# Optimization experiments

Measured on AMD Instinct MI355X. Metric: run time of the kernel, lower is better.

The kernel has to match this reference:

```python
"""Hybrid autoregressive decoder trunk with parallel head groups (Hymba-style integration).

Each of the DEPTH layers is one pre-RMSNorm mixer sub-layer:
  h = RMSNorm(x);  p = h @ W_in            (one combined input projection)
  p -> [ z | RWKV-7 group | mLSTM group | MLA group | differential-attention group ]
  y = concat(beta_A*A, beta_B*B, beta_C*C, beta_D*D) * silu(z)
  x = x + y @ W_out                         (one output projection)
Every mixer is causal (position t reads positions <= t).
Inputs: x (BATCH, SEQ, D_MODEL) float32 and per-layer parameters stacked on a leading DEPTH
axis (the RWKV-7 value-residual LoRA exists only for layers 1..DEPTH-1).
Output: (BATCH, SEQ, D_MODEL).
"""
import math
import jax
import jax.numpy as jnp
from jax import lax
import numpy as np

D_MODEL = 2048
BATCH = 4
SEQ = 4096
DEPTH = 2

D_MIX = D_MODEL
N_GROUPS = 4
GROUP_W = D_MIX // N_GROUPS
ROPE_THETA = 500000.0
NORM_EPS = 1e-6
Q_BLOCK = 128

RW_HEAD = 64
RW_HEADS = GROUP_W // RW_HEAD
RW_DECAY_LORA = 32
RW_A_LORA = 32
RW_V_LORA = 32
RW_GN_EPS = 64e-5
RW_COLS = 3 * GROUP_W + RW_DECAY_LORA + RW_A_LORA

ML_HEADS = 4
ML_HEAD = GROUP_W // ML_HEADS
ML_CONV = 4
ML_CHUNK = 64
ML_COLS = 4 * GROUP_W + 2 * ML_HEADS

MLA_HEADS = 4
MLA_V = GROUP_W // MLA_HEADS
MLA_NOPE = 128
MLA_ROPE = 64
MLA_QK = MLA_NOPE + MLA_ROPE
MLA_Q_LORA = 384
MLA_KV_LORA = 256
MLA_COLS = MLA_Q_LORA + MLA_KV_LORA + MLA_ROPE

DA_HEADS = 4
DA_V = GROUP_W // DA_HEADS
DA_QK = DA_V // 2
DA_ROT = DA_QK // 4
DA_COLS = 3 * GROUP_W

IN_WIDTHS = (D_MIX, RW_COLS, ML_COLS, MLA_COLS, DA_COLS)
N_IN = sum(IN_WIDTHS)


def _split(a, widths):
    idx = [int(i) for i in np.cumsum(widths)[:-1]]
    return jnp.split(a, idx, axis=-1)


def rms_norm(x, g, eps=NORM_EPS):
    xf = x.astype(jnp.float32)
    return xf * lax.rsqrt(jnp.mean(xf * xf, -1, keepdims=True) + eps) * g.astype(jnp.float32)


def rope_tables(T, rot_dim):
    inv = ROPE_THETA ** (-jnp.arange(0, rot_dim, 2, dtype=jnp.float32) / rot_dim)
    ang = jnp.arange(T, dtype=jnp.float32)[:, None] * inv[None, :]
    return jnp.cos(ang), jnp.sin(ang)


def apply_rope(x, cos, sin):
    half = x.shape[-1] // 2
    extra = x.ndim - 3
    c = cos.reshape((cos.shape[0],) + (1,) * extra + (half,))
    s = sin.reshape((sin.shape[0],) + (1,) * extra + (half,))
    x1, x2 = x[..., :half], x[..., half:]
    return jnp.concatenate([x1 * c - x2 * s, x2 * c + x1 * s], axis=-1)


def _token_shift(p, mu):
    prev = jnp.pad(p, ((0, 0), (1, 0), (0, 0)))[:, :-1]
    return p + (prev - p) * mu


def _causal_dwconv(x, w, b):
    K, C = w.shape
    out = lax.conv_general_dilated(x, w.astype(x.dtype)[:, None, :], window_strides=(1,),
                                   padding=[(K - 1, 0)], dimension_numbers=('NWC', 'WIO', 'NWC'),
                                   feature_group_count=C)
    return out + b.astype(x.dtype)


def causal_attention_blocks(q, k, v, coeffs, scale):
    B, T, H, M, dk = q.shape
    nb = T // Q_BLOCK
    qb = jnp.moveaxis(q.astype(jnp.float32).reshape(B, nb, Q_BLOCK, H, M, dk), 1, 0)
    kf = k.astype(jnp.float32)
    vf = v.astype(jnp.float32)
    kpos = jnp.arange(T)
    neg = jnp.finfo(jnp.float32).min

    def one_block(args):
        q_blk, start = args
        qpos = start + jnp.arange(Q_BLOCK)
        s = jnp.einsum('bqhmd,bkhmd->bhmqk', q_blk, kf) * scale
        s = jnp.where(kpos[None, :] <= qpos[:, None], s, neg)
        p = jax.nn.softmax(s, axis=-1)
        attn = jnp.einsum('m,bhmqk->bhqk', coeffs, p)
        return jnp.einsum('bhqk,bkhv->bqhv', attn, vf)

    out = lax.map(one_block, (qb, jnp.arange(nb) * Q_BLOCK))
    return jnp.moveaxis(out, 0, 1).reshape(B, T, H, v.shape[-1])


def _group_norm(y, w, b, eps):
    H, N = y.shape[-2:]
    mu = jnp.mean(y, -1, keepdims=True)
    var = jnp.mean(jnp.square(y - mu), -1, keepdims=True)
    return (y - mu) * lax.rsqrt(var + eps) * w.reshape(H, N) + b.reshape(H, N)


def _wkv7_scan(r, w, k, v, kk, a):
    B, T, H, N = r.shape

    def step(S, inp):
        r_t, w_t, k_t, v_t, kk_t, a_t = inp
        sa = jnp.einsum('bhvk,bhk->bhv', S, -kk_t)
        S = S * w_t[:, :, None, :] + sa[..., None] * (kk_t * a_t)[:, :, None, :] + v_t[..., None] * k_t[:, :, None, :]
        return S, jnp.einsum('bhvk,bhk->bhv', S, r_t)

    xs = tuple(jnp.moveaxis(t, 1, 0) for t in (r, w, k, v, kk, a))
    _, y = lax.scan(step, jnp.zeros((B, H, N, N), jnp.float32), xs)
    return jnp.moveaxis(y, 0, 1)


def rwkv7_group(p, v_first, mu, w0, w_up, a0, a_up, v_res, k_k, k_a, r_k, ln_w, ln_b):
    B, T, _ = p.shape
    p = _token_shift(p.astype(jnp.float32), mu)
    r, k, v, wd, ad = _split(p, (GROUP_W, GROUP_W, GROUP_W, RW_DECAY_LORA, RW_A_LORA))
    decay = jnp.exp(-jnp.exp(-jax.nn.softplus(-(w0 + jnp.tanh(wd) @ w_up)) - 0.5))
    a = jax.nn.sigmoid(a0 + ad @ a_up)
    if v_res is None:
        v_first = v
    else:
        v0, v_dn, v_up = v_res
        v = v + (v_first - v) * jax.nn.sigmoid(v0 + (v @ v_dn) @ v_up)

    def hd(t):
        return t.reshape(B, T, RW_HEADS, RW_HEAD)

    kk = hd(k * k_k)
    kk = kk / jnp.maximum(jnp.sqrt(jnp.sum(kk * kk, -1, keepdims=True)), 1e-12)
    k = k * (1.0 + (a - 1.0) * k_a)
    r, k, v, decay, a = hd(r), hd(k), hd(v), hd(decay), hd(a)
    y = _wkv7_scan(r, decay, k, v, kk, a)
    y = _group_norm(y, ln_w, ln_b, RW_GN_EPS) + jnp.sum(r * k * r_k, -1, keepdims=True) * v
    return y.reshape(B, T, GROUP_W), v_first


def _mlstm_chunkwise(q, k, v, i_pre, log_f):
    B, H, T, dk = q.shape
    dv = v.shape[-1]
    L = ML_CHUNK
    NC = T // L
    q = q.reshape(B, H, NC, L, dk)
    k = k.reshape(B, H, NC, L, dk)
    v = v.reshape(B, H, NC, L, dv)
    ig = i_pre.reshape(B, H, NC, L)
    b = jnp.cumsum(log_f.reshape(B, H, NC, L), axis=-1)
    b_last = b[..., -1]
    g = b_last[..., None] - b + ig
    g_max = jnp.max(g, axis=-1)
    wgt = jnp.exp(g - g_max[..., None])
    C_chunk = jnp.einsum('bhcs,bhcsv,bhcsk->bhcvk', wgt, v, k)
    n_chunk = jnp.einsum('bhcs,bhcsk->bhck', wgt, k)

    def step(carry, inp):
        C, n, m = carry
        bl, gm, Cc, nc = inp
        m_new = jnp.maximum(bl + m, gm)
        a_old = jnp.exp(bl + m - m_new)
        a_new = jnp.exp(gm - m_new)
        C_new = a_old[..., None, None] * C + a_new[..., None, None] * Cc
        n_new = a_old[..., None] * n + a_new[..., None] * nc
        return (C_new, n_new, m_new), (C, n, m)

    init = (jnp.zeros((B, H, dv, dk), jnp.float32), jnp.zeros((B, H, dk), jnp.float32),
            jnp.zeros((B, H), jnp.float32))
    xs = (jnp.moveaxis(b_last, 2, 0), jnp.moveaxis(g_max, 2, 0),
          jnp.moveaxis(C_chunk, 2, 0), jnp.moveaxis(n_chunk, 2, 0))
    _, (C_prev, n_prev, m_prev) = lax.scan(step, init, xs)
    C_prev = jnp.moveaxis(C_prev, 0, 2)
    n_prev = jnp.moveaxis(n_prev, 0, 2)
    m_prev = jnp.moveaxis(m_prev, 0, 2)

    mask = jnp.tril(jnp.ones((L, L), dtype=bool))
    D = b[..., :, None] - b[..., None, :] + ig[..., None, :]
    D = jnp.where(mask, D, -jnp.inf)
    inter_log = b + m_prev[..., None]
    m_j = jnp.maximum(inter_log, jnp.max(D, axis=-1))
    s = jnp.einsum('bhcjd,bhcsd->bhcjs', q, k) * jnp.exp(D - m_j[..., None])
    inter_w = jnp.exp(inter_log - m_j)
    num = jnp.einsum('bhcjs,bhcsv->bhcjv', s, v) + inter_w[..., None] * jnp.einsum('bhcvk,bhcjk->bhcjv', C_prev, q)
    den = jnp.sum(s, axis=-1) + inter_w * jnp.einsum('bhck,bhcjk->bhcj', n_prev, q)
    h = num / jnp.maximum(jnp.abs(den), jnp.exp(-m_j))[..., None]
    return h.reshape(B, H, T, dv)


def mlstm_group(p, conv_w, conv_b, i_b, f_b, norm_g):
    B, T, _ = p.shape
    qk, v, o, ig, fg = _split(p.astype(jnp.float32), (2 * GROUP_W, GROUP_W, GROUP_W, ML_HEADS, ML_HEADS))
    qk = jax.nn.silu(_causal_dwconv(qk, conv_w, conv_b))
    q, k = _split(qk, (GROUP_W, GROUP_W))

    def hd(t):
        return t.reshape(B, T, ML_HEADS, ML_HEAD).transpose(0, 2, 1, 3)

    i_pre = jnp.transpose(ig + i_b, (0, 2, 1))
    log_f = jnp.transpose(jax.nn.log_sigmoid(fg + f_b), (0, 2, 1))
    h = _mlstm_chunkwise(hd(q), hd(k) * ML_HEAD ** -0.5, hd(v), i_pre, log_f)
    h = rms_norm(h.transpose(0, 2, 1, 3), norm_g.reshape(ML_HEADS, ML_HEAD))
    h = jax.nn.sigmoid(o).reshape(B, T, ML_HEADS, ML_HEAD) * h
    return h.reshape(B, T, GROUP_W)


def mla_group(p, cos, sin, q_norm_g, kv_norm_g, w_q_b, w_kv_b, q_g, k_g):
    B, T, _ = p.shape
    q_lat, kv_lat, k_pe = _split(p.astype(jnp.float32), (MLA_Q_LORA, MLA_KV_LORA, MLA_ROPE))
    q = (rms_norm(q_lat, q_norm_g) @ w_q_b).reshape(B, T, MLA_HEADS, MLA_QK)
    kv = (rms_norm(kv_lat, kv_norm_g) @ w_kv_b).reshape(B, T, MLA_HEADS, MLA_NOPE + MLA_V)
    k_nope, v = kv[..., :MLA_NOPE], kv[..., MLA_NOPE:]
    k = jnp.concatenate([k_nope, jnp.broadcast_to(k_pe[:, :, None, :], (B, T, MLA_HEADS, MLA_ROPE))], -1)
    q = rms_norm(q, q_g)
    k = rms_norm(k, k_g)
    q = jnp.concatenate([q[..., :MLA_NOPE], apply_rope(q[..., MLA_NOPE:], cos, sin)], -1)
    k = jnp.concatenate([k[..., :MLA_NOPE], apply_rope(k[..., MLA_NOPE:], cos, sin)], -1)
    o = causal_attention_blocks(q[:, :, :, None, :], k[:, :, :, None, :], v,
                                jnp.ones((1,), jnp.float32), MLA_QK ** -0.5)
    return o.reshape(B, T, GROUP_W)


def diff_attn_group(p, layer, cos, sin, q_g, k_g, lq1, lk1, lq2, lk2, sub_g):
    B, T, _ = p.shape
    q, k, v = _split(p.astype(jnp.float32), (GROUP_W, GROUP_W, GROUP_W))
    q = rms_norm(q.reshape(B, T, DA_HEADS, 2, DA_QK), q_g)
    k = rms_norm(k.reshape(B, T, DA_HEADS, 2, DA_QK), k_g)
    q = jnp.concatenate([apply_rope(q[..., :DA_ROT], cos, sin), q[..., DA_ROT:]], -1)
    k = jnp.concatenate([apply_rope(k[..., :DA_ROT], cos, sin), k[..., DA_ROT:]], -1)
    v = v.reshape(B, T, DA_HEADS, DA_V)
    lam_init = 0.8 - 0.6 * math.exp(-0.3 * layer)
    lam = (jnp.exp(jnp.sum(lq1.astype(jnp.float32) * lk1.astype(jnp.float32)))
           - jnp.exp(jnp.sum(lq2.astype(jnp.float32) * lk2.astype(jnp.float32))) + lam_init)
    coeffs = jnp.stack([jnp.ones((), jnp.float32), -lam])
    o = causal_attention_blocks(q, k, v, coeffs, DA_QK ** -0.5)
    o = rms_norm(o, sub_g) * (1.0 - lam_init)
    return o.reshape(B, T, GROUP_W)


def setup_inputs(seed: int = 0) -> dict:
    key = jax.random.key(seed)
    ks = iter(jax.random.split(key, 48))
    f32 = jnp.float32
    L = DEPTH
    G = GROUP_W

    def nrm(shape, scale):
        return scale * jax.random.normal(next(ks), shape, f32)

    def gain(shape):
        return 1.0 + nrm(shape, 0.02)

    return {
        'x': jax.random.normal(next(ks), (BATCH, SEQ, D_MODEL), f32),
        'norm_g': gain((L, D_MODEL)),
        'w_in': nrm((L, D_MODEL, N_IN), D_MODEL ** -0.5),
        'w_out': nrm((L, D_MIX, D_MODEL), D_MIX ** -0.5),
        'branch_beta': gain((L, N_GROUPS)),
        'rw_mu': jax.random.uniform(next(ks), (L, RW_COLS), f32),
        'rw_w0': jax.random.uniform(next(ks), (L, G), f32, -6.0, 1.0),
        'rw_w_up': nrm((L, RW_DECAY_LORA, G), 0.1 * RW_DECAY_LORA ** -0.5),
        'rw_a0': nrm((L, G), 0.1),
        'rw_a_up': nrm((L, RW_A_LORA, G), 0.1 * RW_A_LORA ** -0.5),
        'rw_v0': 1.0 + nrm((L - 1, G), 0.1),
        'rw_v_dn': nrm((L - 1, G, RW_V_LORA), G ** -0.5),
        'rw_v_up': nrm((L - 1, RW_V_LORA, G), 0.1 * RW_V_LORA ** -0.5),
        'rw_k_k': 0.85 + nrm((L, G), 0.05),
        'rw_k_a': 1.0 + nrm((L, G), 0.05),
        'rw_r_k': nrm((L, RW_HEADS, RW_HEAD), 0.1),
        'rw_ln_w': gain((L, G)),
        'rw_ln_b': nrm((L, G), 0.02),
        'ml_conv_w': nrm((L, ML_CONV, 2 * G), ML_CONV ** -0.5),
        'ml_conv_b': nrm((L, 2 * G), 0.02),
        'ml_i_b': nrm((L, ML_HEADS), 0.1),
        'ml_f_b': jax.random.uniform(next(ks), (L, ML_HEADS), f32, 3.0, 6.0),
        'ml_norm_g': gain((L, G)),
        'mla_q_norm_g': gain((L, MLA_Q_LORA)),
        'mla_kv_norm_g': gain((L, MLA_KV_LORA)),
        'mla_w_q_b': nrm((L, MLA_Q_LORA, MLA_HEADS * MLA_QK), MLA_Q_LORA ** -0.5),
        'mla_w_kv_b': nrm((L, MLA_KV_LORA, MLA_HEADS * (MLA_NOPE + MLA_V)), MLA_KV_LORA ** -0.5),
        'mla_q_g': gain((L, MLA_QK)),
        'mla_k_g': gain((L, MLA_QK)),
        'da_q_g': gain((L, DA_QK)),
        'da_k_g': gain((L, DA_QK)),
        'da_lq1': nrm((L, DA_QK), 0.1),
        'da_lk1': nrm((L, DA_QK), 0.1),
        'da_lq2': nrm((L, DA_QK), 0.1),
        'da_lk2': nrm((L, DA_QK), 0.1),
        'da_sub_g': gain((L, DA_V)),
    }


def reference(x, norm_g, w_in, w_out, branch_beta, rw_mu, rw_w0, rw_w_up, rw_a0, rw_a_up,
              rw_v0, rw_v_dn, rw_v_up, rw_k_k, rw_k_a, rw_r_k, rw_ln_w, rw_ln_b,
              ml_conv_w, ml_conv_b, ml_i_b, ml_f_b, ml_norm_g,
              mla_q_norm_g, mla_kv_norm_g, mla_w_q_b, mla_w_kv_b, mla_q_g, mla_k_g,
              da_q_g, da_k_g, da_lq1, da_lk1, da_lq2, da_lk2, da_sub_g):
    T = x.shape[1]
    cos_mla, sin_mla = rope_tables(T, MLA_ROPE)
    cos_da, sin_da = rope_tables(T, DA_ROT)
    v_first = None
    for l in range(DEPTH):
        h = rms_norm(x, norm_g[l]).astype(x.dtype)
        p = h @ w_in[l]
        z, p_rw, p_ml, p_mla, p_da = _split(p, IN_WIDTHS)
        v_res = None if l == 0 else (rw_v0[l - 1], rw_v_dn[l - 1], rw_v_up[l - 1])
        y_rw, v_first = rwkv7_group(p_rw, v_first, rw_mu[l], rw_w0[l], rw_w_up[l], rw_a0[l], rw_a_up[l],
                                    v_res, rw_k_k[l], rw_k_a[l], rw_r_k[l], rw_ln_w[l], rw_ln_b[l])
        y_ml = mlstm_group(p_ml, ml_conv_w[l], ml_conv_b[l], ml_i_b[l], ml_f_b[l], ml_norm_g[l])
        y_mla = mla_group(p_mla, cos_mla, sin_mla, mla_q_norm_g[l], mla_kv_norm_g[l],
                          mla_w_q_b[l], mla_w_kv_b[l], mla_q_g[l], mla_k_g[l])
        y_da = diff_attn_group(p_da, l, cos_da, sin_da, da_q_g[l], da_k_g[l],
                               da_lq1[l], da_lk1[l], da_lq2[l], da_lk2[l], da_sub_g[l])
        beta = branch_beta[l].astype(jnp.float32)
        y = jnp.concatenate([beta[0] * y_rw, beta[1] * y_ml, beta[2] * y_mla, beta[3] * y_da], axis=-1)
        y = y * jax.nn.silu(z.astype(jnp.float32))
        x = x + (y.astype(x.dtype) @ w_out[l]).astype(x.dtype)
    return x
```

## Files before the change

kernel.hip:

```cpp
#include <hip/hip_runtime.h>
#include <hip/hip_cooperative_groups.h>
#include <cstdio>
#include <cstdint>
namespace cg = cooperative_groups;

typedef unsigned short bf16_t;
typedef short bf16x8 __attribute__((ext_vector_type(8)));
typedef float f32x4 __attribute__((ext_vector_type(4)));
typedef float f32x16 __attribute__((ext_vector_type(16)));
typedef unsigned u32x4 __attribute__((ext_vector_type(4)));
typedef unsigned u32x2 __attribute__((ext_vector_type(2)));
#define LAS __attribute__((address_space(3)))

constexpr int NTOK = 16384, DM = 2048, TT = 4096, NBATCH = 4, NP = 7936, NIN = 7944;
constexpr int C_Z = 0, C_RWR = 2048, C_RWK = 2560, C_RWV = 3072, C_RWWD = 3584;
constexpr int C_MLQ = 3648, C_MLK = 4160, C_MLV = 4672, C_MLO = 5184;
constexpr int C_QLAT = 5696, C_KVLAT = 6080, C_KPE = 6336;
constexpr int C_DAQ = 6400, C_DAK = 6912, C_DAV = 7424;
constexpr int Y_RW = 0, Y_ML = 512, Y_MLA = 1024, Y_DA = 1536;
constexpr int GATE_COL = 5696;

constexpr size_t MiB = 1u << 20;
constexpr size_t WS_CTL = 0;
__host__ __device__ constexpr size_t WS_WIN(int l) { return (1 + 31 * (size_t)l) * MiB; }
__host__ __device__ constexpr size_t WS_WOUT(int l) { return (63 + 8 * (size_t)l) * MiB; }
__host__ __device__ constexpr size_t WS_WQ(int l) { return 79 * MiB + (size_t)l * 655360; }
__host__ __device__ constexpr size_t WS_WKV(int l) { return 79 * MiB + 2 * 655360 + (size_t)l * 524288; }
__host__ __device__ constexpr size_t WS_WG(int l) { return 79 * MiB + 2 * 655360 + 2 * 524288 + (size_t)l * 65536; }
constexpr size_t WS_ROPE = 81 * MiB + 524288;
constexpr size_t WS_RSTD = 83 * MiB;
constexpr size_t WS_VDNT = 83 * MiB + 131072;
constexpr size_t WS_GATES = 83 * MiB + 524288;
constexpr size_t WS_VL = 84 * MiB;
constexpr size_t WS_XB = 86 * MiB;
constexpr size_t WS_P = 150 * MiB;
constexpr size_t WS_QRAW = 398 * MiB;
constexpr size_t WS_KVRAW = 422 * MiB;
constexpr size_t WS_KMLA = 454 * MiB;
constexpr size_t WS_VFIRST = 478 * MiB;
constexpr size_t WS_BV = 494 * MiB;
constexpr size_t WS_END = 510 * MiB;

struct Params { const float* in[36]; float* out; unsigned char* ws; };

__device__ __forceinline__ float bf2f(bf16_t v) { return __uint_as_float((unsigned)v << 16); }
__device__ __forceinline__ unsigned f2bf(float f) { unsigned u = __float_as_uint(f); return (u + 0x7fffu + ((u >> 16) & 1u)) >> 16; }
__device__ __forceinline__ unsigned pk2(float lo, float hi) { return f2bf(lo) | (f2bf(hi) << 16); }
__device__ __forceinline__ float dpp_sel(float v, const int sel) {
    const int x = __builtin_bit_cast(int, v); int r;
    if (sel == 0) r = __builtin_amdgcn_update_dpp(0, x, 0xB1, 0xF, 0xF, true);
    else if (sel == 1) r = __builtin_amdgcn_update_dpp(0, x, 0x4E, 0xF, 0xF, true);
    else if (sel == 2) r = __builtin_amdgcn_update_dpp(0, x, 0x141, 0xF, 0xF, true);
    else r = __builtin_amdgcn_update_dpp(0, x, 0x140, 0xF, 0xF, true);
    return __builtin_bit_cast(float, r);
}
__device__ __forceinline__ float wave_sum(float v) {
    v += dpp_sel(v, 0); v += dpp_sel(v, 1); v += dpp_sel(v, 2); v += dpp_sel(v, 3);
    const int x = __builtin_bit_cast(int, v);
    const float s0 = __builtin_bit_cast(float, __builtin_amdgcn_readlane(x, 0)), s1 = __builtin_bit_cast(float, __builtin_amdgcn_readlane(x, 16));
    const float s2 = __builtin_bit_cast(float, __builtin_amdgcn_readlane(x, 32)), s3 = __builtin_bit_cast(float, __builtin_amdgcn_readlane(x, 48));
    return (s0 + s1) + (s2 + s3);
}
__device__ __forceinline__ float xor32_get(float v) { int l_; asm volatile("v_mbcnt_lo_u32_b32 %0, -1, 0\n\tv_mbcnt_hi_u32_b32 %0, -1, %0" : "=v"(l_));
    return __builtin_bit_cast(float, __builtin_amdgcn_ds_bpermute((l_ ^ 32) << 2, __builtin_bit_cast(int, v))); }
__device__ __forceinline__ float xor32_sum(float v) { return v + xor32_get(v); }
__device__ __forceinline__ float xor32_max(float v) { return fmaxf(v, xor32_get(v)); }
__device__ __forceinline__ float xor32_max_fast(float v) { float a = v, b; asm volatile("s_nop 1\n\tv_mov_b32 %1, %0\n\ts_nop 1\n\tv_permlane32_swap_b32 %0, %1\n\ts_nop 1" : "+v"(a), "=&v"(b)); return fmaxf(a, b); }
__device__ __forceinline__ float scan_sum64(float v) {
#define SC_STEP(ctrl, rm) v += __builtin_bit_cast(float, __builtin_amdgcn_update_dpp(0, __builtin_bit_cast(int, v), ctrl, rm, 0xF, false))
    SC_STEP(0x111, 0xF); SC_STEP(0x112, 0xF); SC_STEP(0x114, 0xF); SC_STEP(0x118, 0xF); SC_STEP(0x142, 0xA); SC_STEP(0x143, 0xC);
#undef SC_STEP
    return v;
}
__device__ __forceinline__ float scan_max64(float v) {
    const int ninf = (int)0xff800000u;
#define SC_STEP(ctrl, rm) v = fmaxf(v, __builtin_bit_cast(float, __builtin_amdgcn_update_dpp(ninf, __builtin_bit_cast(int, v), ctrl, rm, 0xF, false)))
    SC_STEP(0x111, 0xF); SC_STEP(0x112, 0xF); SC_STEP(0x114, 0xF); SC_STEP(0x118, 0xF); SC_STEP(0x142, 0xA); SC_STEP(0x143, 0xC);
#undef SC_STEP
    return v;
}
__device__ __forceinline__ float lane63(float v) { return __builtin_bit_cast(float, __builtin_amdgcn_readlane(__builtin_bit_cast(int, v), 63)); }
__device__ __forceinline__ float softplusf_(float x) { return x > 20.f ? x : log1pf(expf(x)); }
#define LDS_WAIT() asm volatile("s_waitcnt lgkmcnt(0)" ::: "memory")
#define LDS_BARRIER() do { asm volatile("s_waitcnt lgkmcnt(0)" ::: "memory"); __builtin_amdgcn_s_barrier(); asm volatile("" ::: "memory"); } while (0)
__device__ __forceinline__ int lane_id_opaque() { int l; asm volatile("v_mbcnt_lo_u32_b32 %0, -1, 0\n\tv_mbcnt_hi_u32_b32 %0, -1, %0" : "=v"(l)); return l; }
#define PHASE_TID(wid) ((wid) * 64 + lane_id_opaque())
#define OPAQUE_S(x) asm volatile("" : "+s"(x))

__device__ __forceinline__ void sincos_d(double x, double& s, double& c) {
    const double k = rint(x * 0.6366197723675814);
    double r = fma(-k, 1.5707963267948966, x); r = fma(-k, 6.123233995736766e-17, r);
    const int q = (int)((long long)k) & 3;
    const double r2 = r * r;
    const double sp = r * (1.0 + r2 * (-1.0 / 6 + r2 * (1.0 / 120 + r2 * (-1.0 / 5040 + r2 * (1.0 / 362880 + r2 * (-1.0 / 39916800 + r2 * (1.0 / 6227020800.0)))))));
    const double cp = 1.0 + r2 * (-0.5 + r2 * (1.0 / 24 + r2 * (-1.0 / 720 + r2 * (1.0 / 40320 + r2 * (-1.0 / 3628800 + r2 * (1.0 / 479001600.0 + r2 * (-1.0 / 87178291200.0)))))));
    if (q == 0) { s = sp; c = cp; } else if (q == 1) { s = cp; c = -sp; } else if (q == 2) { s = -sp; c = -cp; } else { s = -cp; c = sp; }
}
__device__ __forceinline__ float inv_mla(int i) {
    const float t[32] = {1.000000000e+00f, 6.636012793e-01f, 4.403665960e-01f, 2.922278047e-01f, 1.939227432e-01f, 1.286873668e-01f, 8.539710194e-02f, 5.666962266e-02f, 3.760603070e-02f, 2.495540865e-02f, 1.656043902e-02f, 1.098952908e-02f, 7.292664610e-03f, 4.839421250e-03f, 3.211445874e-03f, 2.131119603e-03f, 1.414213562e-03f, 9.384738514e-04f, 6.227723788e-04f, 4.132725589e-04f, 2.742481884e-04f, 1.819914323e-04f, 1.207697351e-04f, 8.014294872e-05f, 5.318296098e-05f, 3.529227615e-05f, 2.341999971e-05f, 1.554154005e-05f, 1.031338616e-05f, 6.843975370e-06f, 4.541670478e-06f, 3.013858077e-06f};
    float r = t[0];
#pragma unroll
    for (int j = 1; j < 32; ++j) r = (i == j) ? t[j] : r;
    return r;
}
__device__ __forceinline__ float inv_da(int i) {
    const float t[8] = {1.000000000e+00f, 1.939227432e-01f, 3.760603070e-02f, 7.292664610e-03f, 1.414213562e-03f, 2.742481884e-04f, 5.318296098e-05f, 1.031338616e-05f};
    float r = t[0];
#pragma unroll
    for (int j = 1; j < 8; ++j) r = (i == j) ? t[j] : r;
    return r;
}

namespace pg8 {
constexpr int BM = 256, BK = 64, HALF = 128, HTB = HALF * BK * 2, STAGE_BYTES = 8 * HTB, NXCD = 8, WGM = 8;
__host__ __device__ __forceinline__ int lds_byte(int r, int c) { const int st = (r >> 4) * 2 + (c >> 5), rr = r & 15, cc = c & 31, ob = rr * 64 + cc * 2; return st * 1024 + (ob ^ (((ob >> 9) & 1) << 5)); }
__host__ __device__ __forceinline__ void stage_rc(int b, int& R, int& C) { const int st = b / 1024, sb = b % 1024, swz = sb ^ (((sb >> 9) & 1) << 5); R = (st >> 1) * 16 + swz / 64; C = (st & 1) * 32 + (swz % 64) / 2; }
__host__ __device__ __forceinline__ int perm32(int rho) { const int n = rho >> 4, i = rho & 15; return 8 * (i >> 2) + 4 * n + (i & 3); }
struct Unit { int pm, pn; };
struct Gemm { const bf16_t* A; const bf16_t* Bt; int M, N, K, lda; };
struct StaticOrder {
    int nM, nN, nwg, G, c;
    __host__ __device__ void init(int M, int N, int G_, int c_) { nM = M / BM; nN = N / BM; nwg = nM * nN; G = G_; c = c_; }
    __host__ __device__ bool next(int i, Unit& u) const {
        const long L = (long)i * G + c; if (L >= nwg) return false;
        int wgid = (int)L; { const int q = nwg / NXCD, r = nwg % NXCD, xcd = wgid % NXCD, off = wgid / NXCD; wgid = (xcd < r ? xcd * (q + 1) : r * (q + 1) + (xcd - r) * q) + off; }
        const int nig = WGM * nN, gid = wgid / nig, fm = gid * WGM, gsz = (nM - fm) < WGM ? (nM - fm) : WGM;
        u.pm = fm + ((wgid % nig) % gsz); u.pn = (wgid % nig) / gsz; return true;
    }
};
__device__ __forceinline__ unsigned cvt_pk_bf16(float lo, float hi) { unsigned r; asm volatile("v_cvt_pk_bf16_f32 %0, %1, %2" : "=v"(r) : "v"(lo), "v"(hi)); return r; }

struct EpiRowScaleBf16 {
    static constexpr bool PERM = true;
    bf16_t* O; const float* rs; int ldc; int pad;
    __device__ __forceinline__ void operator()(const f32x4 (&acc)[2][2][4][2], const Unit& u, int wr, int wc, int fr, int fq) const {
        const int row0 = u.pm * BM + wr * 64 + fr, col0 = u.pn * BM + wc * 32 + 8 * fq;
#pragma unroll
        for (int ai = 0; ai < 2; ++ai)
#pragma unroll
            for (int m = 0; m < 4; ++m) {
                const int row = row0 + ai * HALF + m * 16; const float sc = rs ? rs[row] : 1.f; bf16_t* rowp = O + (size_t)row * ldc + col0;
#pragma unroll
                for (int bj = 0; bj < 2; ++bj) { f32x4 v0 = acc[ai][bj][m][0] * sc, v1 = acc[ai][bj][m][1] * sc;
                    u32x4 w; w.x = cvt_pk_bf16(v0[0], v0[1]); w.y = cvt_pk_bf16(v0[2], v0[3]); w.z = cvt_pk_bf16(v1[0], v1[1]); w.w = cvt_pk_bf16(v1[2], v1[3]);
                    *(u32x4*)(rowp + bj * HALF) = w; } }
    }
};
struct EpiResidual {
    static constexpr bool PERM = false;
    const float* base; float* out; int ldc; int pad;
    __device__ __forceinline__ void operator()(const f32x4 (&acc)[2][2][4][2], const Unit& u, int wr, int wc, int fr, int fq) const {
        const int col0 = u.pn * BM + wc * 32 + 4 * fq;
#pragma unroll
        for (int ai = 0; ai < 2; ++ai)
#pragma unroll
            for (int m = 0; m < 4; ++m) { const size_t off = (size_t)(u.pm * BM + ai * HALF + wr * 64 + m * 16 + fr) * ldc + col0;
#pragma unroll
                for (int bj = 0; bj < 2; ++bj)
#pragma unroll
                    for (int n = 0; n < 2; ++n) { const f32x4 bs = *(const f32x4*)(base + off + bj * HALF + n * 16); *(f32x4*)(out + off + bj * HALF + n * 16) = bs + acc[ai][bj][m][n]; } }
    }
};

template <class Epi, class Sched, bool ALIGN_EPI>
__device__ __forceinline__ void gemm_phase(LAS unsigned char* lds, const Gemm g, const Sched& S, const Epi& E, const int wid) {
    const int tid = PHASE_TID(wid);
    const int lane = tid & 63, wr = wid >> 2, wc = wid & 3, fr = lane & 15, fq = lane >> 4;
    const int K = g.K, nt = K / BK, lda = g.lda;
    unsigned voffA[2], voffB[2];
#pragma unroll
    for (int i = 0; i < 2; ++i) { int R, C; stage_rc(tid * 16 + i * 8192, R, C); const int Rb = Epi::PERM ? ((R & ~31) + perm32(R & 31)) : R;
        voffA[i] = (unsigned)(R * lda + C) * 2u; voffB[i] = (unsigned)(Rb * K + C) * 2u; }
    const size_t kstep = (size_t)(BK * 2);
    const size_t hstepA = (size_t)HALF * lda * 2, hstepB = (size_t)HALF * K * 2;
    const size_t tstepA = 2 * hstepA, tstepB = 2 * hstepB;
    const unsigned ldsw = (unsigned)wid * 1024u;
    const int aoff = lds_byte(wr * 64 + fr, fq * 8), boff = lds_byte(wc * 32 + fr, fq * 8);
#define PG8_SA(b, h) (((b) * 2 + (h)) * HTB)
#define PG8_SB(b, h) ((4 + (b) * 2 + (h)) * HTB)
#define PG8_STAGE(bufoff, gbase, voff) do { _Pragma("unroll") for (int _i = 0; _i < 2; ++_i) \
        __builtin_amdgcn_global_load_lds((const unsigned*)((const char*)(gbase) + (voff)[_i]), (LAS unsigned*)(lds + (bufoff) + ldsw + _i * 8192), 16, 0, 0); } while (0)
#define PG8_LDA(dst, b, h) do { _Pragma("unroll") for (int m = 0; m < 4; ++m) _Pragma("unroll") for (int k = 0; k < 2; ++k) dst[m][k] = *(const LAS bf16x8*)(lds + PG8_SA(b, h) + aoff + m * 2048 + k * 1024); } while (0)
#define PG8_LDB(dst, b, h) do { _Pragma("unroll") for (int n = 0; n < 2; ++n) _Pragma("unroll") for (int k = 0; k < 2; ++k) dst[n][k] = *(const LAS bf16x8*)(lds + PG8_SB(b, h) + boff + n * 2048 + k * 1024); } while (0)
#define PG8_MMA(ai, bj, At, Bt) do { __builtin_amdgcn_s_setprio(1); _Pragma("unroll") for (int m = 0; m < 4; ++m) _Pragma("unroll") for (int n = 0; n < 2; ++n) _Pragma("unroll") for (int k = 0; k < 2; ++k) \
        acc[ai][bj][m][n] = __builtin_amdgcn_mfma_f32_16x16x32_bf16(Bt[n][k], At[m][k], acc[ai][bj][m][n], 0, 0, 0); __builtin_amdgcn_s_setprio(0); } while (0)
#define PG8_WAIT_V(n) asm volatile("s_waitcnt vmcnt(" #n ")" ::: "memory")
#define PG8_WAIT_L(n) asm volatile("s_waitcnt lgkmcnt(" #n ")" ::: "memory")
#define PG8_BAR __builtin_amdgcn_s_barrier()
#define PG8_SCHED __builtin_amdgcn_sched_barrier(0)
    Unit cur, nxt; int ui = 0;
    if (!S.next(0, cur)) return;
    f32x4 acc[2][2][4][2];
#pragma unroll
    for (int a = 0; a < 2; ++a)
#pragma unroll
        for (int b = 0; b < 2; ++b)
#pragma unroll
            for (int m = 0; m < 4; ++m)
#pragma unroll
                for (int n = 0; n < 2; ++n) acc[a][b][m][n] = (f32x4){0.f, 0.f, 0.f, 0.f};
    bf16x8 At[4][2], B0[2][2], B1[2][2];
    const char* cA = (const char*)g.A + (size_t)cur.pm * tstepA; const char* cB = (const char*)g.Bt + (size_t)cur.pn * tstepB;
    PG8_STAGE(PG8_SB(0, 0), cB, voffB); PG8_STAGE(PG8_SB(0, 1), cB + hstepB, voffB); PG8_STAGE(PG8_SA(0, 0), cA, voffA); PG8_STAGE(PG8_SA(0, 1), cA + hstepA, voffA);
    if (wr == 1) PG8_BAR;
    PG8_WAIT_V(2); PG8_BAR;
    PG8_STAGE(PG8_SB(1, 0), cB + kstep, voffB); PG8_STAGE(PG8_SA(1, 0), cA + kstep, voffA); PG8_STAGE(PG8_SB(1, 1), cB + hstepB + kstep, voffB);
    PG8_WAIT_V(6); PG8_BAR;
    for (;;) {
        const bool has_next = S.next(ui + 1, nxt);
        const char* nA = has_next ? (const char*)g.A + (size_t)nxt.pm * tstepA : cA; const char* nB = has_next ? (const char*)g.Bt + (size_t)nxt.pn * tstepB : cB;
        for (int t = 0; t < nt; t += 2) {
            const bool last = (t == nt - 2);
            const char* a1 = cA + (size_t)(t + 1) * kstep;
            const char* a2 = last ? nA : cA + (size_t)(t + 2) * kstep; const char* b2 = last ? nB : cB + (size_t)(t + 2) * kstep;
            const char* a3 = a2 + kstep; const char* b3 = b2 + kstep;
            PG8_LDB(B0, 0, 0); PG8_LDB(B1, 0, 1); PG8_SCHED; PG8_LDA(At, 0, 0); PG8_STAGE(PG8_SA(1, 1), a1 + hstepA, voffA);
            PG8_WAIT_V(8); PG8_WAIT_L(0); PG8_BAR; PG8_MMA(0, 0, At, B0); PG8_MMA(0, 1, At, B1); PG8_BAR; PG8_SCHED;
            PG8_LDA(At, 0, 1); PG8_STAGE(PG8_SB(0, 0), b2, voffB); PG8_STAGE(PG8_SB(0, 1), b2 + hstepB, voffB); PG8_STAGE(PG8_SA(0, 0), a2, voffA);
            PG8_WAIT_V(8); PG8_WAIT_L(0); PG8_BAR; PG8_MMA(1, 0, At, B0); PG8_MMA(1, 1, At, B1); PG8_BAR; PG8_SCHED;
            PG8_LDB(B0, 1, 0); PG8_LDB(B1, 1, 1); PG8_SCHED; PG8_LDA(At, 1, 0); PG8_STAGE(PG8_SA(0, 1), a2 + hstepA, voffA);
            PG8_WAIT_V(8); PG8_WAIT_L(0); PG8_BAR; PG8_MMA(0, 0, At, B0); PG8_MMA(0, 1, At, B1); PG8_BAR; PG8_SCHED;
            PG8_LDA(At, 1, 1); PG8_STAGE(PG8_SB(1, 0), b3, voffB); PG8_STAGE(PG8_SB(1, 1), b3 + hstepB, voffB); PG8_STAGE(PG8_SA(1, 0), a3, voffA);
            PG8_WAIT_V(8); PG8_WAIT_L(0); PG8_BAR; PG8_MMA(1, 0, At, B0); PG8_MMA(1, 1, At, B1); PG8_BAR; PG8_SCHED;
        }
        if constexpr (ALIGN_EPI) { if (wr == 0) PG8_BAR; }
        E(acc, cur, wr, wc, fr, fq);
        if (!has_next) break;
#pragma unroll
        for (int a = 0; a < 2; ++a)
#pragma unroll
            for (int b = 0; b < 2; ++b)
#pragma unroll
                for (int m = 0; m < 4; ++m)
#pragma unroll
                    for (int n = 0; n < 2; ++n) acc[a][b][m][n] = (f32x4){0.f, 0.f, 0.f, 0.f};
        cur = nxt; cA = nA; cB = nB; ++ui;
        if constexpr (ALIGN_EPI) { if (wr == 1) PG8_BAR; }
    }
    PG8_WAIT_V(0);
    if constexpr (!ALIGN_EPI) { if (wr == 0) PG8_BAR; }
    PG8_BAR;
#undef PG8_SA
#undef PG8_SB
#undef PG8_STAGE
#undef PG8_LDA
#undef PG8_LDB
#undef PG8_MMA
#undef PG8_WAIT_V
#undef PG8_WAIT_L
#undef PG8_BAR
#undef PG8_SCHED
}
}

__device__ __forceinline__ void tr_item(const float* __restrict__ W, int ldw, int k0, int nsrc0, const float* __restrict__ g, bf16_t* WT, int K, int ndst0, LAS float* scr, int lane) {
    const int c4 = lane & 7, r8 = lane >> 3;
    f32x4 v[8];
#pragma unroll
    for (int i = 0; i < 8; ++i) v[i] = *(const f32x4*)(W + (size_t)(k0 + r8 + 8 * i) * ldw + nsrc0 + 4 * c4);
    f32x4 g0 = {1.f, 1.f, 1.f, 1.f}, g1 = g0;
    if (g) { g0 = *(const f32x4*)(g + k0 + 8 * c4); g1 = *(const f32x4*)(g + k0 + 8 * c4 + 4); }
#pragma unroll
    for (int i = 0; i < 8; ++i) *(LAS f32x4*)(scr + (r8 + 8 * i) * 36 + 4 * c4) = v[i];
    LDS_WAIT();
    const int c = lane & 7;
#pragma unroll
    for (int j = 0; j < 4; ++j) { const int n = (lane >> 3) + 8 * j; const LAS float* s = scr + (8 * c) * 36 + n;
        u32x4 o; o.x = pk2(s[0 * 36] * g0[0], s[1 * 36] * g0[1]); o.y = pk2(s[2 * 36] * g0[2], s[3 * 36] * g0[3]); o.z = pk2(s[4 * 36] * g1[0], s[5 * 36] * g1[1]); o.w = pk2(s[6 * 36] * g1[2], s[7 * 36] * g1[3]);
        *(u32x4*)(WT + (size_t)(ndst0 + n) * K + k0 + 8 * c) = o; }
    LDS_WAIT();
}

__device__ __forceinline__ void prologue_phase(const Params& P, LAS unsigned char* lds, const int wid) {
    const int tid = PHASE_TID(wid), lane = tid & 63, wave = wid, nw = blockDim.x >> 6;
    const int gw = blockIdx.x * nw + wave, NGW = gridDim.x * nw;
    LAS float* scr = (LAS float*)lds + wave * (64 * 36);
    constexpr int I_IN = 32 * (NP / 32), I_OUT = 32 * (DM / 32), I_Q = 6 * 24, I_KV = 4 * 32, I_L = I_IN + I_OUT + I_Q + I_KV;
    for (int it = gw; it < 2 * I_L; it += NGW) {
        const int l = it / I_L; int r = it % I_L;
        unsigned char* ws = P.ws;
        if (r < I_IN) { const int nb = r % (NP / 32), kb = r / (NP / 32), n0 = nb * 32; const int ns = n0 >= GATE_COL ? n0 + 8 : n0;
            tr_item(P.in[2] + (size_t)l * DM * NIN, NIN, kb * 64, ns, P.in[1] + l * DM, (bf16_t*)(ws + WS_WIN(l)), DM, n0, scr, lane); continue; }
        r -= I_IN;
        if (r < I_OUT) { const int nb = r % (DM / 32), kb = r / (DM / 32);
            tr_item(P.in[3] + (size_t)l * DM * DM, DM, kb * 64, nb * 32, nullptr, (bf16_t*)(ws + WS_WOUT(l)), DM, nb * 32, scr, lane); continue; }
        r -= I_OUT;
        if (r < I_Q) { const int nb = r % 24, kb = r / 24;
            tr_item(P.in[25] + (size_t)l * 384 * 768, 768, kb * 64, nb * 32, P.in[23] + l * 384, (bf16_t*)(ws + WS_WQ(l)), 384, nb * 32, scr, lane); continue; }
        r -= I_Q;
        { const int nb = r % 32, kb = r / 32;
            tr_item(P.in[26] + (size_t)l * 256 * 1024, 1024, kb * 64, nb * 32, P.in[24] + l * 256, (bf16_t*)(ws + WS_WKV(l)), 256, nb * 32, scr, lane); }
    }
    const int gt = blockIdx.x * blockDim.x + tid, NGT = gridDim.x * blockDim.x;
    for (int i = gt; i < 2 * 8 * DM; i += NGT) { const int l = i / (8 * DM), j = (i / DM) % 8, k = i % DM;
        ((float*)(P.ws + WS_WG(l)))[j * DM + k] = P.in[1][l * DM + k] * P.in[2][(size_t)l * DM * NIN + (size_t)k * NIN + GATE_COL + j]; }
    for (int i = gt; i < 32 * 512; i += NGT) { const int j = i >> 9, c = i & 511; ((bf16_t*)(P.ws + WS_VDNT))[i] = (bf16_t)f2bf(P.in[11][c * 32 + j]); }
    float* rope = (float*)(P.ws + WS_ROPE);
    for (int i = gt; i < TT * 32; i += NGT) { const int t = i >> 5, j = i & 31; const float ang = (float)t * inv_mla(j); double s, c; sincos_d((double)ang, s, c); rope[i] = (float)c; rope[TT * 32 + i] = (float)s; }
    for (int i = gt; i < TT * 8; i += NGT) { const int t = i >> 3, j = i & 7; const float ang = (float)t * inv_da(j); double s, c; sincos_d((double)ang, s, c); rope[2 * TT * 32 + i] = (float)c; rope[2 * TT * 32 + TT * 8 + i] = (float)s; }
}

__device__ __forceinline__ void p1_phase(const Params& P, int l, LAS unsigned char* lds, const int wid) {
    const int tid = PHASE_TID(wid), lane = tid & 63, wave = wid, nw = blockDim.x >> 6;
    const int gw = blockIdx.x * nw + wave, NGW = gridDim.x * nw;
    const float* x = l == 0 ? P.in[0] : P.out;
    bf16_t* xb = (bf16_t*)(P.ws + WS_XB); float* rstd = (float*)(P.ws + WS_RSTD); float* gates = (float*)(P.ws + WS_GATES);
    { const f32x4* wg = (const f32x4*)(P.ws + WS_WG(l)); LAS f32x4* wl = (LAS f32x4*)lds;
#pragma unroll
      for (int i = 0; i < 8; ++i) wl[tid + 512 * i] = wg[tid + 512 * i]; }
    __syncthreads();
    const LAS f32x4* wl = (const LAS f32x4*)lds + lane;
    f32x4 v[8], nx[8];
    if (gw < NTOK) { const f32x4* xr = (const f32x4*)(x + (size_t)gw * DM);
#pragma unroll
        for (int j = 0; j < 8; ++j) nx[j] = xr[lane + 64 * j]; }
    for (int row = gw; row < NTOK; row += NGW) {
        float ss = 0.f;
#pragma unroll
        for (int j = 0; j < 8; ++j) { v[j] = nx[j]; ss += v[j][0] * v[j][0] + v[j][1] * v[j][1] + v[j][2] * v[j][2] + v[j][3] * v[j][3]; }
        if (row + NGW < NTOK) { const f32x4* xr = (const f32x4*)(x + (size_t)(row + NGW) * DM);
#pragma unroll
            for (int j = 0; j < 8; ++j) nx[j] = xr[lane + 64 * j]; }
        ss = wave_sum(ss);
        const float rs = rsqrtf(ss * (1.0f / DM) + 1e-6f);
#pragma unroll
        for (int j = 0; j < 8; ++j) { u32x2 o; o.x = pk2(v[j][0], v[j][1]); o.y = pk2(v[j][2], v[j][3]); *(u32x2*)(xb + (size_t)row * DM + 4 * (lane + 64 * j)) = o; }
        float gv = 0.f;
#pragma unroll 2
        for (int g = 0; g < 8; ++g) { float d = 0.f;
#pragma unroll
            for (int j = 0; j < 8; ++j) { const f32x4 ww = wl[g * 512 + 64 * j]; d += v[j][0] * ww[0] + v[j][1] * ww[1] + v[j][2] * ww[2] + v[j][3] * ww[3]; }
            d = wave_sum(d); if (lane == g) gv = d * rs; }
        if (lane < 8) gates[row * 8 + lane] = gv;
        if (lane == 0) rstd[row] = rs;
    }
    __syncthreads();
}

__device__ __forceinline__ float dppx(float v, const int sel) {
    const int x = __builtin_bit_cast(int, v); int r;
    if (sel == 0) r = __builtin_amdgcn_update_dpp(0, x, 0xB1, 0xF, 0xF, true);
    else if (sel == 1) r = __builtin_amdgcn_update_dpp(0, x, 0x4E, 0xF, 0xF, true);
    else if (sel == 2) r = __builtin_amdgcn_update_dpp(0, x, 0x141, 0xF, 0xF, true);
    else r = __builtin_amdgcn_update_dpp(0, x, 0x140, 0xF, 0xF, true);
    return __builtin_bit_cast(float, r);
}
__device__ __forceinline__ float sum4(float v) { v += dppx(v, 0); v += dppx(v, 1); return v; }
__device__ __forceinline__ float sum8(float v) { v = sum4(v); v += dppx(v, 2); return v; }
__device__ __forceinline__ float sum16(float v) { v = sum8(v); v += dppx(v, 3); return v; }
__device__ __forceinline__ float sum64(float v) {
    v = sum16(v); const int x = __builtin_bit_cast(int, v);
    const float s0 = __builtin_bit_cast(float, __builtin_amdgcn_readlane(x, 0)), s1 = __builtin_bit_cast(float, __builtin_amdgcn_readlane(x, 16));
    const float s2 = __builtin_bit_cast(float, __builtin_amdgcn_readlane(x, 32)), s3 = __builtin_bit_cast(float, __builtin_amdgcn_readlane(x, 48));
    return (s0 + s1) + (s2 + s3);
}
__device__ __forceinline__ float blo(unsigned w) { return __uint_as_float(w << 16); }
__device__ __forceinline__ float bhi(unsigned w) { return __uint_as_float(w & 0xffff0000u); }

__device__ __forceinline__ void vl_phase(const Params& P, const int wid, const int bid, const int G) {
    const int tid = PHASE_TID(wid);
    const int lane = tid & 63, r32 = lane & 31, hh = lane >> 5, nw = blockDim.x >> 6;
    const bf16_t* p = (const bf16_t*)(P.ws + WS_P); const bf16_t* vdt = (const bf16_t*)(P.ws + WS_VDNT); bf16_t* vlb = (bf16_t*)(P.ws + WS_VL);
    const float* mu = P.in[5] + 1 * 1600 + 1024;
    for (int tile = bid * nw + wid; tile < NTOK / 32; tile += G * nw) {
        const int tok = tile * 32 + r32, t = tok % TT;
        const bf16_t* cur = p + (size_t)tok * NP + C_RWV + 8 * hh;
        f32x16 acc;
#pragma unroll
        for (int r = 0; r < 16; ++r) acc[r] = 0.f;
#pragma unroll 4
        for (int ks = 0; ks < 32; ++ks) {
            const u32x4 c4 = *(const u32x4*)(cur + 16 * ks); u32x4 p4 = *(const u32x4*)(cur + 16 * ks - (t > 0 ? NP : 0));
            if (t == 0) p4 = (u32x4){0u, 0u, 0u, 0u};
            const f32x4 m0 = *(const f32x4*)(mu + 16 * ks + 8 * hh), m1 = *(const f32x4*)(mu + 16 * ks + 8 * hh + 4);
            u32x4 w;
            { const float a0 = blo(c4.x), a1 = bhi(c4.x), a2 = blo(c4.y), a3 = bhi(c4.y), b0 = blo(p4.x), b1 = bhi(p4.x), b2 = blo(p4.y), b3 = bhi(p4.y);
              w.x = pk2(a0 + (b0 - a0) * m0[0], a1 + (b1 - a1) * m0[1]); w.y = pk2(a2 + (b2 - a2) * m0[2], a3 + (b3 - a3) * m0[3]); }
            { const float a0 = blo(c4.z), a1 = bhi(c4.z), a2 = blo(c4.w), a3 = bhi(c4.w), b0 = blo(p4.z), b1 = bhi(p4.z), b2 = blo(p4.w), b3 = bhi(p4.w);
              w.z = pk2(a0 + (b0 - a0) * m1[0], a1 + (b1 - a1) * m1[1]); w.w = pk2(a2 + (b2 - a2) * m1[2], a3 + (b3 - a3) * m1[3]); }
            const bf16x8 bfrag = *(const bf16x8*)(vdt + (size_t)r32 * 512 + 16 * ks + 8 * hh);
            acc = __builtin_amdgcn_mfma_f32_32x32x16_bf16(__builtin_bit_cast(bf16x8, w), bfrag, acc, 0, 0, 0);
        }
#pragma unroll
        for (int r = 0; r < 16; ++r) vlb[(size_t)(tile * 32 + (r & 3) + 8 * (r >> 2) + 4 * hh) * 32 + r32] = (bf16_t)f2bf(acc[r]);
    }
}

struct MRaw { unsigned ql[3], kl[2]; u32x2 qw[3], kw[3]; u32x4 v; };
__device__ __forceinline__ void mla_load(MRaw& R, const Params& P, const int tok, const int lane) {
    const int hd = lane >> 4, d0 = 12 * (lane & 15);
    const bf16_t* prow = (const bf16_t*)(P.ws + WS_P) + (size_t)tok * NP;
    const unsigned* ql = (const unsigned*)(prow + C_QLAT) + 3 * lane; const unsigned* kl = (const unsigned*)(prow + C_KVLAT) + 2 * lane;
#pragma unroll
    for (int j = 0; j < 3; ++j) R.ql[j] = ql[j];
#pragma unroll
    for (int j = 0; j < 2; ++j) R.kl[j] = kl[j];
    const u32x2* qrow = (const u32x2*)((const bf16_t*)(P.ws + WS_QRAW) + (size_t)tok * 768 + 192 * hd + d0);
#pragma unroll
    for (int j = 0; j < 3; ++j) R.qw[j] = qrow[j];
    const bf16_t* kvr = (const bf16_t*)(P.ws + WS_KVRAW) + (size_t)tok * 1024 + 256 * hd;
#pragma unroll
    for (int j = 0; j < 3; ++j) { const int d = d0 + 4 * j; const bf16_t* src = d < 128 ? kvr + d : prow + (C_KPE - 128) + d; R.kw[j] = *(const u32x2*)src; }
    R.v = *(const u32x4*)(kvr + 128 + 8 * (lane & 15));
}
__device__ __forceinline__ void mla_proc2(MRaw& RA, MRaw& RB, const Params& P, const int tokA, const int tokB, const int nextA, const int nextB, const int lane, LAS float* sq, LAS float* sk, const float (&gq)[12], const float (&gk)[12]) {
    const int hd = lane >> 4, d0 = 12 * (lane & 15);
    f32x4 cs[2][3], sn[2][3];
#pragma unroll
    for (int t = 0; t < 2; ++t) { const int tk = (t ? tokB : tokA) % TT; const float* cosm = (const float*)(P.ws + WS_ROPE) + tk * 32; const float* sinm = cosm + TT * 32;
#pragma unroll
        for (int k = 0; k < 3; ++k) { const int i = (d0 + 4 * k) & 31; cs[t][k] = *(const f32x4*)(cosm + i); sn[t][k] = *(const f32x4*)(sinm + i); } }
    float xq[2][12], xk[2][12], rskv[2];
#pragma unroll
    for (int t = 0; t < 2; ++t) { const MRaw& R = t ? RB : RA;
        float s1 = 0.f, s2 = 0.f;
#pragma unroll
        for (int j = 0; j < 3; ++j) s1 += blo(R.ql[j]) * blo(R.ql[j]) + bhi(R.ql[j]) * bhi(R.ql[j]);
#pragma unroll
        for (int j = 0; j < 2; ++j) s2 += blo(R.kl[j]) * blo(R.kl[j]) + bhi(R.kl[j]) * bhi(R.kl[j]);
        const float rsq = rsqrtf(sum64(s1) * (1.0f / 384.f) + 1e-6f); rskv[t] = rsqrtf(sum64(s2) * (1.0f / 256.f) + 1e-6f);
        float ssq = 0.f, ssk = 0.f;
#pragma unroll
        for (int j = 0; j < 3; ++j) { xq[t][4 * j] = blo(R.qw[j].x) * rsq; xq[t][4 * j + 1] = bhi(R.qw[j].x) * rsq; xq[t][4 * j + 2] = blo(R.qw[j].y) * rsq; xq[t][4 * j + 3] = bhi(R.qw[j].y) * rsq; }
#pragma unroll
        for (int j = 0; j < 12; ++j) { const int d = d0 + j; const unsigned w_ = (j & 2) ? R.kw[j >> 2].y : R.kw[j >> 2].x; xk[t][j] = ((j & 1) ? bhi(w_) : blo(w_)) * (d < 128 ? rskv[t] : 1.0f); ssq += xq[t][j] * xq[t][j]; ssk += xk[t][j] * xk[t][j]; }
        const float rnq = rsqrtf(sum16(ssq) * (1.0f / 192.f) + 1e-6f), rnk = rsqrtf(sum16(ssk) * (1.0f / 192.f) + 1e-6f);
#pragma unroll
        for (int j = 0; j < 12; ++j) { xq[t][j] *= rnq * gq[j]; xk[t][j] *= rnk * gk[j]; sq[768 * t + 192 * hd + d0 + j] = xq[t][j]; sk[768 * t + 192 * hd + d0 + j] = xk[t][j]; }
    }
    const u32x4 vraw[2] = {RA.v, RB.v};
    if (nextA >= 0) { mla_load(RA, P, nextA, lane); mla_load(RB, P, nextB, lane); }
    LDS_WAIT();
#pragma unroll
    for (int t = 0; t < 2; ++t) { const int tok = t ? tokB : tokA;
#pragma unroll
        for (int j = 0; j < 12; ++j) { const int d = d0 + j;
            const int dp = d < 128 ? d : (d < 160 ? d + 32 : d - 32);
            const float pq = sq[768 * t + 192 * hd + dp], pk = sk[768 * t + 192 * hd + dp];
            const float c_ = cs[t][j >> 2][j & 3], s_ = sn[t][j >> 2][j & 3];
            const float sg = d < 128 ? 0.f : (d < 160 ? -s_ : s_), cg = d < 128 ? 1.f : c_;
            xq[t][j] = xq[t][j] * cg + pq * sg; xk[t][j] = xk[t][j] * cg + pk * sg; }
        u32x2* qrow = (u32x2*)((bf16_t*)(P.ws + WS_QRAW) + (size_t)tok * 768 + 192 * hd + d0);
        u32x2* krow = (u32x2*)((bf16_t*)(P.ws + WS_KMLA) + (size_t)tok * 768 + 192 * hd + d0);
#pragma unroll
        for (int j = 0; j < 3; ++j) { u32x2 a_, b2; a_.x = pk2(xq[t][4 * j], xq[t][4 * j + 1]); a_.y = pk2(xq[t][4 * j + 2], xq[t][4 * j + 3]); b2.x = pk2(xk[t][4 * j], xk[t][4 * j + 1]); b2.y = pk2(xk[t][4 * j + 2], xk[t][4 * j + 3]); qrow[j] = a_; krow[j] = b2; }
        { u32x4 v = vraw[t];
#pragma unroll
          for (int j = 0; j < 4; ++j) v[j] = pk2(blo(v[j]) * rskv[t], bhi(v[j]) * rskv[t]);
          *(u32x4*)((bf16_t*)(P.ws + WS_KVRAW) + (size_t)tok * 1024 + 256 * hd + 128 + 8 * (lane & 15)) = v; }
    }
    LDS_WAIT();
}
__device__ __forceinline__ void mla_prep_phase(const Params& P, int l, LAS unsigned char* lds, const int wid, const int bid, const int G) {
    const int tid = PHASE_TID(wid);
    const int lane = tid & 63, nw = blockDim.x >> 6, d0 = 12 * (lane & 15);
    LAS float* sq = (LAS float*)lds + wid * 3072; LAS float* sk = sq + 1536;
    const float* qg = P.in[27] + l * 192 + d0; const float* kg = P.in[28] + l * 192 + d0;
    float gq[12], gk[12];
#pragma unroll
    for (int j = 0; j < 12; ++j) { gq[j] = qg[j]; gk[j] = kg[j]; }
    const int stride = G * nw; int tok = bid * nw + wid;
    MRaw RA, RB;
    if (tok < NTOK) { mla_load(RA, P, tok, lane); mla_load(RB, P, tok + stride < NTOK ? tok + stride : tok, lane); }
#pragma unroll 1
    while (tok < NTOK) {
        const int tB = tok + stride < NTOK ? tok + stride : tok;
        const int nA = tok + 2 * stride, nB = nA + stride < NTOK ? nA + stride : nA;
        mla_proc2(RA, RB, P, tok, tB, nA < NTOK ? nA : -1, nB, lane, sq, sk, gq, gk);
        tok = nA;
    }
}

struct DRaw { u32x4 a, b; f32x4 c0, c1, s0, s1; };
__device__ __forceinline__ void da_load(DRaw& R, const Params& P, const int tok, const int lane) {
    const u32x4* ptr = (const u32x4*)((const bf16_t*)(P.ws + WS_P) + (size_t)tok * NP + C_DAQ + 16 * lane);
    R.a = ptr[0]; R.b = ptr[1];
    const float* cosd = (const float*)(P.ws + WS_ROPE) + 2 * TT * 32 + (tok % TT) * 8; const float* sind = cosd + TT * 8;
    R.c0 = *(const f32x4*)cosd; R.c1 = *(const f32x4*)(cosd + 4); R.s0 = *(const f32x4*)sind; R.s1 = *(const f32x4*)(sind + 4);
}
__device__ __forceinline__ void da_proc(const DRaw& R, const Params& P, const int tok, const int lane, const float (&gv)[16]) {
    float x[16];
#pragma unroll
    for (int j = 0; j < 4; ++j) { x[2 * j] = blo(R.a[j]); x[2 * j + 1] = bhi(R.a[j]); x[8 + 2 * j] = blo(R.b[j]); x[8 + 2 * j + 1] = bhi(R.b[j]); }
    float ss = 0.f;
#pragma unroll
    for (int j = 0; j < 16; ++j) ss += x[j] * x[j];
    const float r = rsqrtf(sum4(ss) * (1.0f / 64.f) + 1e-6f);
#pragma unroll
    for (int j = 0; j < 16; ++j) x[j] *= r * gv[j];
    const bool rot = (lane & 3) == 0;
#pragma unroll
    for (int i = 0; i < 8; ++i) { const float c = i < 4 ? R.c0[i & 3] : R.c1[i & 3], sn = i < 4 ? R.s0[i & 3] : R.s1[i & 3];
        const float x1 = x[i], x2 = x[8 + i]; const float y1 = x1 * c - x2 * sn, y2 = x2 * c + x1 * sn; x[i] = rot ? y1 : x1; x[8 + i] = rot ? y2 : x2; }
    u32x4 oa, ob;
#pragma unroll
    for (int j = 0; j < 4; ++j) { oa[j] = pk2(x[2 * j], x[2 * j + 1]); ob[j] = pk2(x[8 + 2 * j], x[8 + 2 * j + 1]); }
    u32x4* ptr = (u32x4*)((bf16_t*)(P.ws + WS_P) + (size_t)tok * NP + C_DAQ + 16 * lane);
    ptr[0] = oa; ptr[1] = ob;
}
__device__ __forceinline__ void da_prep_phase(const Params& P, int l, const int wid, const int bid, const int G) {
    const int tid = PHASE_TID(wid);
    const int lane = tid & 63, nw = blockDim.x >> 6;
    const float* g = (lane < 32 ? P.in[29] : P.in[30]) + l * 64 + 16 * (lane & 3);
    float gv[16];
#pragma unroll
    for (int j = 0; j < 16; ++j) gv[j] = g[j];
    const int stride = G * nw; int tok = bid * nw + wid;
    DRaw R0, R1, R2, R3;
    if (tok < NTOK) da_load(R0, P, tok, lane);
    if (tok + stride < NTOK) da_load(R1, P, tok + stride, lane);
#pragma unroll 1
    for (; tok < NTOK; tok += 4 * stride) {
        if (tok + 2 * stride < NTOK) da_load(R2, P, tok + 2 * stride, lane);
        if (tok + 3 * stride < NTOK) da_load(R3, P, tok + 3 * stride, lane);
        if (tok + stride < NTOK) { da_proc(R0, P, tok, lane, gv); da_proc(R1, P, tok + stride, lane, gv); }
        else da_proc(R0, P, tok, lane, gv);
        if (tok + 2 * stride < NTOK) {
            if (tok + 4 * stride < NTOK) da_load(R0, P, tok + 4 * stride, lane);
            if (tok + 5 * stride < NTOK) da_load(R1, P, tok + 5 * stride, lane);
            if (tok + 3 * stride < NTOK) { da_proc(R2, P, tok + 2 * stride, lane, gv); da_proc(R3, P, tok + 3 * stride, lane, gv); }
            else da_proc(R2, P, tok + 2 * stride, lane, gv);
        }
    }
}

namespace att {
typedef short s16x4 __attribute__((ext_vector_type(4)));
typedef float f32x2_t __attribute__((ext_vector_type(2))); typedef __bf16 bf16x2_t __attribute__((ext_vector_type(2)));
__device__ __forceinline__ unsigned cvtpk(float lo, float hi) { f32x2_t v = {lo, hi}; bf16x2_t b = __builtin_convertvector(v, bf16x2_t); return __builtin_bit_cast(unsigned, b); }
__device__ __forceinline__ s16x4 vtr(LAS unsigned char* p) { return __builtin_bit_cast(s16x4, __builtin_amdgcn_ds_read_tr16_b64_v4i16((LAS s16x4*)p)); }
#define MFMA32(a, b, c) __builtin_amdgcn_mfma_f32_32x32x16_bf16((a), (b), (c), 0, 0, 0)
constexpr int VPITCH = 320;
constexpr int UNIT_OFF = 140 * 1024;

template <int DQK>
__device__ __forceinline__ void flash_map(LAS unsigned char* lds, const bf16_t* Qp, int qpitch, const bf16_t* Kp, int kpitch, const bf16_t* Vp, int vpitch,
                                          size_t tokb, int q0, float sc, f32x16 (&o)[4], const int wid, const int tid) {
    constexpr int KP = DQK * 2 + 16, KBUF = 64 * KP, VBUF = 64 * VPITCH, CPR = DQK / 8, KCH = (64 * CPR) / 512, NKS = DQK / 16;
    const int lane = tid & 63, r32 = lane & 31, hh = lane >> 5;
    constexpr int NPF = DQK == 192 ? 2 : 4;
    constexpr int NKP = DQK == 192 ? 2 : 4;
    constexpr int NKR = DQK == 192 ? 7 : NKS;
    constexpr int QL_OFF = 2 * (64 * (DQK * 2 + 16)) + 2 * (64 * VPITCH), QLP = 176;
    bf16x8 qf[NKR];
    LAS unsigned char* qlds = lds + QL_OFF + wid * (32 * QLP) + r32 * QLP + 16 * hh;
    { const bf16_t* qrow = Qp + (tokb + q0 + 32 * wid + r32) * qpitch + 8 * hh;
#pragma unroll
      for (int ks = 0; ks < NKS; ++ks) { const bf16x8 v = *(const bf16x8*)(qrow + 16 * ks); if (ks < NKR) qf[ks < NKR ? ks : 0] = v; else *(LAS bf16x8*)(qlds + 32 * (ks - NKR)) = v; } }
    const int nkt = (q0 + 256) / 64;
    u32x4 kr[KCH], vr[2];
    int koff[KCH], kl[KCH], voff[2], vl_[2];
#pragma unroll
    for (int i = 0; i < KCH; ++i) { const int c = tid + 512 * i, row = c / CPR, col = c % CPR; koff[i] = row * kpitch + col * 8; kl[i] = row * KP + col * 16; }
#pragma unroll
    for (int i = 0; i < 2; ++i) { const int c = tid + 512 * i, row = c >> 4, col = c & 15; voff[i] = row * vpitch + col * 8; vl_[i] = 2 * KBUF + row * VPITCH + col * 16; }
#define ATT_GLOADK(kt) do { const bf16_t* kt_ = Kp + (tokb + 64 * (kt)) * kpitch; \
        _Pragma("unroll") for (int i_ = 0; i_ < KCH; ++i_) kr[i_] = *(const u32x4*)(kt_ + koff[i_]); } while (0)
#define ATT_GLOADV(kt) do { const bf16_t* vt_ = Vp + (tokb + 64 * (kt)) * vpitch; \
        _Pragma("unroll") for (int i_ = 0; i_ < 2; ++i_) vr[i_] = *(const u32x4*)(vt_ + voff[i_]); } while (0)
#define ATT_LWRITEK(buf) do { _Pragma("unroll") for (int i_ = 0; i_ < KCH; ++i_) *(LAS u32x4*)(lds + (buf) * KBUF + kl[i_]) = kr[i_]; } while (0)
#define ATT_LWRITEV(buf) do { _Pragma("unroll") for (int i_ = 0; i_ < 2; ++i_) *(LAS u32x4*)(lds + (buf) * VBUF + vl_[i_]) = vr[i_]; } while (0)
    float m_run = -INFINITY, l_run = 0.f;
#pragma unroll
    for (int vb = 0; vb < 4; ++vb)
#pragma unroll
        for (int r = 0; r < 16; ++r) o[vb][r] = 0.f;
    { u32x4 k1_[KCH]; const bf16_t* kt1_ = Kp + (tokb + 64) * kpitch;
      ATT_GLOADK(0); ATT_GLOADV(0);
#pragma unroll
      for (int i = 0; i < KCH; ++i) k1_[i] = *(const u32x4*)(kt1_ + koff[i]);
      ATT_LWRITEK(0); ATT_LWRITEV(0);
#pragma unroll
      for (int i = 0; i < KCH; ++i) *(LAS u32x4*)(lds + KBUF + kl[i]) = k1_[i]; }
    if (nkt > 2) ATT_GLOADK(2);
    ATT_GLOADV(1);
    __syncthreads();
    const int qw0 = q0 + 32 * wid, qg = qw0 + r32;
    const int g16 = lane >> 4, i16 = lane & 15;
    const int vlane_off = ((i16 >> 2) + 4 * hh) * VPITCH + (16 * (g16 & 1) + 4 * (i16 & 3)) * 2;
#define ATT_QK(SV, kt_, kb_) do { LAS unsigned char* kbase_ = lds + ((kt_) & 1) * KBUF + (32 * (kb_) + r32) * KP + 16 * hh; \
        _Pragma("unroll") for (int r_ = 0; r_ < 16; ++r_) SV[r_] = 0.f; \
        bf16x8 ka_[NKP];     \
        _Pragma("unroll") for (int ks = 0; ks < NKP; ++ks) ka_[ks] = *(const LAS bf16x8*)(kbase_ + 32 * ks); \
        _Pragma("unroll") for (int ks = 0; ks < NKS; ++ks) { \
            const bf16x8 bq_ = ks < NKR ? qf[ks < NKR ? ks : 0] : *(const LAS bf16x8*)(qlds + 32 * (ks - NKR)); SV = MFMA32(ka_[ks % NKP], bq_, SV); \
            if (ks + NKP < NKS) ka_[ks % NKP] = *(const LAS bf16x8*)(kbase_ + 32 * (ks + NKP)); } } while (0)
#define ATT_EXP(SV, PF) do { float ps_ = 0.f; \
        _Pragma("unroll") for (int r_ = 0; r_ < 16; ++r_) { SV[r_] = __builtin_amdgcn_exp2f(SV[r_] * sc - m_run); ps_ += SV[r_]; } \
        l_run += ps_; \
        _Pragma("unroll") for (int s2 = 0; s2 < 2; ++s2) { u32x4 w_; _Pragma("unroll") for (int j = 0; j < 4; ++j) w_[j] = cvtpk(SV[8 * s2 + 2 * j], SV[8 * s2 + 2 * j + 1]); PF[s2] = __builtin_bit_cast(bf16x8, w_); } } while (0)
#define ATT_PV(PF, kb_) do { LAS unsigned char* vbase_ = lds + 2 * KBUF + (kt & 1) * VBUF + vlane_off + (32 * (kb_)) * VPITCH; \
        bf16x8 vf_[NPF];     \
        _Pragma("unroll") for (int i_ = 0; i_ < NPF; ++i_) { const s16x4 lo_ = vtr(vbase_ + (16 * (i_ >> 2)) * VPITCH + 64 * (i_ & 3)), hi_ = vtr(vbase_ + (16 * (i_ >> 2) + 8) * VPITCH + 64 * (i_ & 3)); \
            vf_[i_] = __builtin_shufflevector(lo_, hi_, 0, 1, 2, 3, 4, 5, 6, 7); } \
        _Pragma("unroll") for (int i_ = 0; i_ < 8; ++i_) { \
            o[i_ & 3] = MFMA32(vf_[i_ % NPF], PF[i_ >> 2], o[i_ & 3]); \
            if (i_ + NPF < 8) { const int n_ = i_ + NPF; const s16x4 lo_ = vtr(vbase_ + (16 * (n_ >> 2)) * VPITCH + 64 * (n_ & 3)), hi_ = vtr(vbase_ + (16 * (n_ >> 2) + 8) * VPITCH + 64 * (n_ & 3)); \
                vf_[i_ % NPF] = __builtin_shufflevector(lo_, hi_, 0, 1, 2, 3, 4, 5, 6, 7); } } } while (0)
#define ATT_RESCALE(mx_) do { if (__any((mx_) > m_run + 8.0f)) { const float m_new_ = fmaxf(m_run, (mx_)); const float alpha_ = __builtin_amdgcn_exp2f(m_run - m_new_); m_run = m_new_; l_run *= alpha_; \
            _Pragma("unroll") for (int vb = 0; vb < 4; ++vb) _Pragma("unroll") for (int r_ = 0; r_ < 16; ++r_) o[vb][r_] *= alpha_; } } while (0)
#define ATT_SMPV(SV, kb_) do { const int k0_ = 64 * kt + 32 * (kb_); float mx_ = -INFINITY; \
        if (k0_ + 31 > qw0) { _Pragma("unroll") for (int r_ = 0; r_ < 16; ++r_) { const int key_ = k0_ + (r_ & 3) + 8 * (r_ >> 2) + 4 * hh; SV[r_] = key_ > qg ? -INFINITY : SV[r_]; mx_ = fmaxf(mx_, SV[r_]); } } \
        else { _Pragma("unroll") for (int r_ = 0; r_ < 16; ++r_) mx_ = fmaxf(mx_, SV[r_]); } \
        mx_ = xor32_max_fast(mx_) * sc; \
        ATT_RESCALE(mx_); \
        bf16x8 pf_[2]; ATT_EXP(SV, pf_); ATT_PV(pf_, kb_); } while (0)
    const int nfull = q0 >> 6;
    f32x16 s0, s1;
    ATT_QK(s0, 0, 0);
    { float mx_ = s0[0];
#pragma unroll
      for (int r = 1; r < 16; ++r) mx_ = fmaxf(mx_, s0[r]);
      mx_ = xor32_max_fast(mx_) * sc; ATT_RESCALE(mx_); }
#define ATT_E1(SC, r_) do { SC[r_] = __builtin_amdgcn_exp2f(SC[r_] * sc - m_run); ps_ += SC[r_]; } while (0)
#define ATT_CV(SC, w_) (cvtpk(SC[2 * (w_)], SC[2 * (w_) + 1]))
#define ATT_STEP(SC, SN, ktn_, kbn_, kbv_, ktnn_, kbnn_) do { \
        LAS unsigned char* kbase_ = lds + ((ktn_) & 1) * KBUF + (32 * (kbn_) + r32) * KP + 16 * hh; \
        LAS unsigned char* knext_ = lds + ((ktnn_) & 1) * KBUF + (32 * (kbnn_) + r32) * KP + 16 * hh;     \
        LAS unsigned char* vbase_ = lds + 2 * KBUF + (kt & 1) * VBUF + vlane_off + (32 * (kbv_)) * VPITCH; \
        bf16x8 vf_[NPF]; u32x4 pw0_, pw1_; float ps_ = 0.f; \
        _Pragma("unroll") for (int r_ = 0; r_ < 16; ++r_) SN[r_] = 0.f; \
        __builtin_amdgcn_sched_barrier(0); \
        _Pragma("unroll") for (int ks = 0; ks < NKS; ++ks) { \
            const bf16x8 bq_ = ks < NKR ? qf[ks < NKR ? ks : 0] : *(const LAS bf16x8*)(qlds + 32 * (ks - NKR)); SN = MFMA32(ka_[ks % NKP], bq_, SN); \
            if (ks + NKP < NKS) ka_[ks % NKP] = *(const LAS bf16x8*)(kbase_ + 32 * (ks + NKP)); \
            if (NKS == 4) { ATT_E1(SC, 2 * ks); ATT_E1(SC, 2 * ks + 1); pw0_[ks] = ATT_CV(SC, ks); } \
            else { if (ks < 8) ATT_E1(SC, ks < 8 ? ks : 0); else pw0_[ks < 8 ? 0 : ks - 8] = ATT_CV(SC, ks < 8 ? 0 : ks - 8); } \
            if (ks >= NKS - (NPF / 2) ) { _Pragma("unroll") for (int i_ = 2 * (ks - (NKS - NPF / 2)); i_ < 2 * (ks - (NKS - NPF / 2)) + 2; ++i_) { \
                const s16x4 lo_ = vtr(vbase_ + (16 * (i_ >> 2)) * VPITCH + 64 * (i_ & 3)), hi_ = vtr(vbase_ + (16 * (i_ >> 2) + 8) * VPITCH + 64 * (i_ & 3)); \
                vf_[i_] = __builtin_shufflevector(lo_, hi_, 0, 1, 2, 3, 4, 5, 6, 7); } } \
            __builtin_amdgcn_sched_barrier(0); } \
        float mxn_ = SN[0]; \
        _Pragma("unroll") for (int i_ = 0; i_ < 8; ++i_) { \
            o[i_ & 3] = MFMA32(vf_[i_ % NPF], __builtin_bit_cast(bf16x8, i_ < 4 ? pw0_ : pw1_), o[i_ & 3]); \
            if (i_ + NPF < 8) { const int n_ = i_ + NPF; const s16x4 lo_ = vtr(vbase_ + (16 * (n_ >> 2)) * VPITCH + 64 * (n_ & 3)), hi_ = vtr(vbase_ + (16 * (n_ >> 2) + 8) * VPITCH + 64 * (n_ & 3)); \
                vf_[i_ % NPF] = __builtin_shufflevector(lo_, hi_, 0, 1, 2, 3, 4, 5, 6, 7); } \
            if (i_ < 4) { ATT_E1(SC, 8 + 2 * (i_ & 3)); ATT_E1(SC, 9 + 2 * (i_ & 3)); pw1_[i_ & 3] = ATT_CV(SC, 4 + (i_ & 3)); } \
            else { const int b_ = 4 * (i_ & 3); mxn_ = fmaxf(fmaxf(mxn_, SN[b_ + (b_ == 0 ? 1 : 0)]), fmaxf(SN[b_ + 1], fmaxf(SN[b_ + 2], SN[b_ + 3]))); \
                   if ((i_ & 3) < NKP) ka_[i_ & 3] = *(const LAS bf16x8*)(knext_ + 32 * (i_ & 3)); } \
            __builtin_amdgcn_sched_barrier(0); } \
        l_run += ps_; \
        mxn_ = xor32_max_fast(mxn_) * sc; ATT_RESCALE(mxn_); } while (0)
    int kt = 0;
    bf16x8 ka_[NKP];
    if (nfull > 0) { LAS unsigned char* kb0_ = lds + (32 + r32) * KP + 16 * hh;
#pragma unroll
        for (int ks = 0; ks < NKP; ++ks) ka_[ks] = *(const LAS bf16x8*)(kb0_ + 32 * ks); }
#pragma unroll 1
    for (; kt < nfull; ++kt) {
        if (kt + 1 < nkt) { ATT_LWRITEV((kt + 1) & 1); if (kt + 2 < nkt) ATT_GLOADV(kt + 2); }
        ATT_STEP(s0, s1, kt, 1, 0, kt + 1, 0);
        LDS_BARRIER();
        if (kt + 2 < nkt) { ATT_LWRITEK(kt & 1); if (kt + 3 < nkt) ATT_GLOADK(kt + 3); }
        ATT_STEP(s1, s0, kt + 1, 0, 1, kt + 1, 1);
        LDS_BARRIER();
    }
#pragma unroll 1
    for (; kt < nkt; ++kt) {
        if (kt + 1 < nkt) { ATT_LWRITEV((kt + 1) & 1); if (kt + 2 < nkt) ATT_GLOADV(kt + 2); }
        const bool do0 = 64 * kt <= qw0 + 31, do1 = 64 * kt + 32 <= qw0 + 31;
        if (do1) ATT_QK(s1, kt, 1);
        if (do0) ATT_SMPV(s0, 0);
        LDS_BARRIER();
        if (kt + 2 < nkt) { ATT_LWRITEK(kt & 1); if (kt + 3 < nkt) ATT_GLOADK(kt + 3); }
        if (kt + 1 < nkt && 64 * (kt + 1) <= qw0 + 31) ATT_QK(s0, kt + 1, 0);
        if (do1) ATT_SMPV(s1, 1);
        LDS_BARRIER();
    }
#undef ATT_STEP
#undef ATT_E1
#undef ATT_CV
#undef ATT_EXP
#undef ATT_PV
#undef ATT_RESCALE
#undef ATT_QK
#undef ATT_SMPV
#undef ATT_GLOADK
#undef ATT_GLOADV
#undef ATT_LWRITEK
#undef ATT_LWRITEV
    l_run = xor32_sum(l_run);
    const float il = 1.0f / l_run;
#pragma unroll
    for (int vb = 0; vb < 4; ++vb)
#pragma unroll
        for (int r = 0; r < 16; ++r) o[vb][r] *= il;
}

__device__ __forceinline__ void attn_phase(const Params& P, int l, LAS unsigned char* lds, unsigned* counter, const int wid) {
    const float LOG2E = 1.4426950408889634f;
    const bf16_t* p = (const bf16_t*)(P.ws + WS_P); bf16_t* y = (bf16_t*)(P.ws + WS_XB);
    const float beta = P.in[4][l * 4 + 2];
    float d1 = 0.f, d2 = 0.f;
    for (int i = 0; i < 64; ++i) { d1 += P.in[31][l * 64 + i] * P.in[32][l * 64 + i]; d2 += P.in[33][l * 64 + i] * P.in[34][l * 64 + i]; }
    const float lam_init = 0.8f - 0.6f * expf(-0.3f * (float)l); const float lam = expf(d1) - expf(d2) + lam_init;
    const float post = (1.0f - lam_init) * P.in[4][l * 4 + 3];
    const float* sg = P.in[35] + l * 128;
#define ATT_SGPRF(x) __builtin_bit_cast(float, __builtin_amdgcn_readfirstlane(__builtin_bit_cast(int, (x))))
    const float beta_s = ATT_SGPRF(beta), lam_s = ATT_SGPRF(lam), post_s = ATT_SGPRF(post);
#undef ATT_SGPRF
    const unsigned long long T0 = 0xda78aef97f635cfull, T1 = 0x1d4962dcd8c9f48ull, T2 = 0x8022190a74ull;
    for (;;) {
        { const int tid0 = PHASE_TID(wid); unsigned* c_ = counter; OPAQUE_S(c_); if (tid0 == 0) *(LAS unsigned*)(lds + UNIT_OFF) = atomicAdd(c_, 1u); }
        __syncthreads();
        const unsigned u = (unsigned)__builtin_amdgcn_readfirstlane((int)*(LAS unsigned*)(lds + UNIT_OFF));
        __syncthreads();
        if (u >= 512u) break;
        const unsigned r = u >> 4; const unsigned e = (unsigned)((r < 12u ? T0 >> (5u * r) : (r < 24u ? T1 >> (5u * (r - 12u)) : T2 >> (5u * (r - 24u)))) & 31ull);
        const int qb = (int)(e & 15u), bh = u & 15, b = bh >> 2, h = bh & 3, q0 = qb * 256;
        const size_t tokb = (size_t)b * TT;
        if (e & 16u) {
            const int tid = PHASE_TID(wid);
            f32x16 o[4];
            flash_map<192>(lds, (const bf16_t*)(P.ws + WS_QRAW) + 192 * h, 768, (const bf16_t*)(P.ws + WS_KMLA) + 192 * h, 768, (const bf16_t*)(P.ws + WS_KVRAW) + 256 * h + 128, 1024, tokb, q0, 0.07216878364870322f * LOG2E, o, wid, tid);
            const int lane = lane_id_opaque(), r32 = lane & 31, hh = lane >> 5;
            const size_t tok = tokb + q0 + 32 * wid + r32;
            const bf16_t* zr = p + tok * NP + C_Z + Y_MLA + 128 * h; bf16_t* yr = y + tok * DM + Y_MLA + 128 * h;
#pragma unroll
            for (int vb = 0; vb < 4; ++vb)
#pragma unroll
                for (int g = 0; g < 4; ++g) { const int vd = 32 * vb + 8 * g + 4 * hh; const u32x2 zz = *(const u32x2*)(zr + vd);
                    const float z0 = __uint_as_float(zz.x << 16), z1 = __uint_as_float(zz.x & 0xffff0000u), z2 = __uint_as_float(zz.y << 16), z3 = __uint_as_float(zz.y & 0xffff0000u);
                    u32x2 w; w.x = pk2(beta_s * o[vb][4 * g] * (z0 / (1.0f + __expf(-z0))), beta_s * o[vb][4 * g + 1] * (z1 / (1.0f + __expf(-z1))));
                    w.y = pk2(beta_s * o[vb][4 * g + 2] * (z2 / (1.0f + __expf(-z2))), beta_s * o[vb][4 * g + 3] * (z3 / (1.0f + __expf(-z3))));
                    *(u32x2*)(yr + vd) = w; }
        } else {
            const int tid = PHASE_TID(wid);
            f32x16 o[4];
            flash_map<64>(lds, p + C_DAQ + 128 * h, NP, p + C_DAK + 128 * h, NP, p + C_DAV + 128 * h, NP, tokb, q0, 0.125f * LOG2E, o, wid, tid);
            const int lane = lane_id_opaque(), r32 = lane & 31, hh = lane >> 5;
            LAS unsigned* stash = (LAS unsigned*)(lds + 61440) + wid * 2048 + lane;
#pragma unroll
            for (int vb = 0; vb < 4; ++vb)
#pragma unroll
                for (int j = 0; j < 8; ++j) stash[(vb * 8 + j) * 64] = cvtpk(o[vb][2 * j], o[vb][2 * j + 1]);
            flash_map<64>(lds, p + C_DAQ + 128 * h + 64, NP, p + C_DAK + 128 * h + 64, NP, p + C_DAV + 128 * h, NP, tokb, q0, 0.125f * LOG2E, o, wid, tid);
            float ss = 0.f;
#pragma unroll
            for (int vb = 0; vb < 4; ++vb)
#pragma unroll
                for (int j = 0; j < 8; ++j) { const unsigned w = stash[(vb * 8 + j) * 64];
                    o[vb][2 * j] = __uint_as_float(w << 16) - lam_s * o[vb][2 * j]; o[vb][2 * j + 1] = __uint_as_float(w & 0xffff0000u) - lam_s * o[vb][2 * j + 1];
                    ss += o[vb][2 * j] * o[vb][2 * j] + o[vb][2 * j + 1] * o[vb][2 * j + 1]; }
            ss = xor32_sum(ss);
            const float rs = rsqrtf(ss * (1.0f / 128.f) + 1e-6f) * post_s;
            const size_t tok = tokb + q0 + 32 * wid + r32;
            const bf16_t* zr = p + tok * NP + C_Z + Y_DA + 128 * h; bf16_t* yr = y + tok * DM + Y_DA + 128 * h;
#pragma unroll
            for (int vb = 0; vb < 4; ++vb)
#pragma unroll
                for (int g = 0; g < 4; ++g) { const int vd = 32 * vb + 8 * g + 4 * hh; const u32x2 zz = *(const u32x2*)(zr + vd); const f32x4 gg = *(const f32x4*)(sg + vd);
                    const float z0 = __uint_as_float(zz.x << 16), z1 = __uint_as_float(zz.x & 0xffff0000u), z2 = __uint_as_float(zz.y << 16), z3 = __uint_as_float(zz.y & 0xffff0000u);
                    u32x2 w; w.x = pk2(rs * gg[0] * o[vb][4 * g] * (z0 / (1.0f + __expf(-z0))), rs * gg[1] * o[vb][4 * g + 1] * (z1 / (1.0f + __expf(-z1))));
                    w.y = pk2(rs * gg[2] * o[vb][4 * g + 2] * (z2 / (1.0f + __expf(-z2))), rs * gg[3] * o[vb][4 * g + 3] * (z3 / (1.0f + __expf(-z3))));
                    *(u32x2*)(yr + vd) = w; }
        }
    }
}
}

namespace wkv {
constexpr int BUF = 6 * 8192;
constexpr int O_W = 0, O_NKK = 8192, O_KKA = 16384, O_KP = 24576, O_R = 32768, O_V = 40960;
constexpr int O_YB = 2 * BUF, O_BON = O_YB + 8192, O_LORA = O_BON + 256, O_MU = O_LORA + 3 * 4096, O_CST = O_MU + 256, O_DSC = O_CST + 9 * 256, O_END = O_DSC + 4 * 3 * 8 * 64 * 4;
static_assert(O_END <= 147456 - 16, "wkv LDS map");
__device__ __forceinline__ float dppf(float v, const int sel) {
    const int x = __builtin_bit_cast(int, v); int r;
    if (sel == 0) r = __builtin_amdgcn_update_dpp(0, x, 0xB1, 0xF, 0xF, true);
    else if (sel == 1) r = __builtin_amdgcn_update_dpp(0, x, 0x4E, 0xF, 0xF, true);
    else if (sel == 2) r = __builtin_amdgcn_update_dpp(0, x, 0x141, 0xF, 0xF, true);
    else r = __builtin_amdgcn_update_dpp(0, x, 0x140, 0xF, 0xF, true);
    return __builtin_bit_cast(float, r);
}
__device__ __forceinline__ float red8(float v) { v += dppf(v, 0); v += dppf(v, 1); v += dppf(v, 2); return v; }
__device__ __forceinline__ float wsum(float v) {
    v += dppf(v, 0); v += dppf(v, 1); v += dppf(v, 2); v += dppf(v, 3);
    const int x = __builtin_bit_cast(int, v);
    const float s0 = __builtin_bit_cast(float, __builtin_amdgcn_readlane(x, 0)), s1 = __builtin_bit_cast(float, __builtin_amdgcn_readlane(x, 16));
    const float s2 = __builtin_bit_cast(float, __builtin_amdgcn_readlane(x, 32)), s3 = __builtin_bit_cast(float, __builtin_amdgcn_readlane(x, 48));
    return (s0 + s1) + (s2 + s3);
}
__device__ __forceinline__ float fsig(float x) { return __builtin_amdgcn_rcpf(1.0f + __expf(-x)); }
typedef float f32x2 __attribute__((ext_vector_type(2)));
#define V2LO(x) __builtin_shufflevector(x, x, 0, 1)
#define V2HI(x) __builtin_shufflevector(x, x, 2, 3)
struct Ops { f32x4 w, n, a, k, r; float vv; };
__device__ __forceinline__ void load_ops(Ops& o, LAS unsigned char* bk, LAS unsigned char* bv, int tt) {
    const int off = tt * 256;
    o.w = *(const LAS f32x4*)(bk + O_W + off); o.n = *(const LAS f32x4*)(bk + O_NKK + off); o.a = *(const LAS f32x4*)(bk + O_KKA + off);
    o.k = *(const LAS f32x4*)(bk + O_KP + off); o.r = *(const LAS f32x4*)(bk + O_R + off);
    o.vv = *(const LAS float*)(bv + off);
}
__device__ __forceinline__ float red16(float v) { v += dppf(v, 0); v += dppf(v, 1); v += dppf(v, 2); v += dppf(v, 3); return v; }
__device__ __forceinline__ void step(const Ops& o, const f32x4 rprev, f32x2 (&S)[2], LAS float* by, int tt) {
    f32x2 p = S[0] * V2LO(o.n); p = S[1] * V2HI(o.n) + p;
    f32x2 u = S[0] * V2LO(rprev); u = S[1] * V2HI(rprev) + u;
    float sa = p.x + p.y, yv = u.x + u.y;
    sa += dppf(sa, 0); yv += dppf(yv, 0); sa += dppf(sa, 1); yv += dppf(yv, 1); sa += dppf(sa, 2); yv += dppf(yv, 2); sa += dppf(sa, 3); yv += dppf(yv, 3);
    const f32x2 sav = {sa, sa}, vvv = {o.vv, o.vv};
    S[0] = S[0] * V2LO(o.w) + (sav * V2LO(o.a) + vvv * V2LO(o.k));
    S[1] = S[1] * V2HI(o.w) + (sav * V2HI(o.a) + vvv * V2HI(o.k));
    if (tt > 0) by[(tt - 1) * 16] = yv;
}

struct HRaw { u32x4 rc, kc, vc, rp, kp, vp, vf; u32x4 wd[2], ad[2], vlp[2]; };
__device__ __forceinline__ void h_load(HRaw& R, const Params& P, const int b, const int h, const int hw, const int lane, const int cc) {
    const bf16_t* p = (const bf16_t*)(P.ws + WS_P); const bf16_t* vfirst = (const bf16_t*)(P.ws + WS_VFIRST);
    const int hh = lane >> 5, c32 = lane & 31, tt = lane >> 3, cg = lane & 7, t0 = cc * 32 + 8 * hw; const size_t tokb = (size_t)b * TT + t0;
    const bf16_t* row = p + (tokb + tt) * NP + 64 * h + 8 * cg;
    const int pm = (t0 + tt) > 0 ? NP : 0;
    R.rc = *(const u32x4*)(row + C_RWR); R.kc = *(const u32x4*)(row + C_RWK); R.vc = *(const u32x4*)(row + C_RWV);
    R.rp = *(const u32x4*)(row - pm + C_RWR); R.kp = *(const u32x4*)(row - pm + C_RWK); R.vp = *(const u32x4*)(row - pm + C_RWV);
    R.vf = *(const u32x4*)(vfirst + (tokb + tt) * 512 + 64 * h + 8 * cg);
    const int lrw = c32 < 9 ? c32 : 0; const int tprev = (int)t0 - 1 + lrw; const bf16_t* lrow = p + ((size_t)b * TT + (tprev < 0 ? 0 : tprev)) * NP + C_RWWD + 8 * hh;
    const int lr = c32 < 8 ? c32 : 0; const bf16_t* vlb = (const bf16_t*)(P.ws + WS_VL);
#pragma unroll
    for (int ks = 0; ks < 2; ++ks) {
        R.wd[ks] = *(const u32x4*)(lrow + 16 * ks); R.ad[ks] = *(const u32x4*)(lrow + 32 + 16 * ks);
        R.vlp[ks] = *(const u32x4*)(vlb + (tokb + lr) * 32 + 16 * ks + 8 * hh);
    }
}
__device__ __forceinline__ bf16x8 shift_pack(const u32x4 c, const u32x4 q, const LAS float* mu8, const float zprev, const float valid, const bool do_tanh) {
    const f32x4 m0 = *(const LAS f32x4*)mu8, m1 = *(const LAS f32x4*)(mu8 + 4); u32x4 w;
#pragma unroll
    for (int j = 0; j < 4; ++j) {
        const float c0 = blo(c[j]), c1 = bhi(c[j]), q0 = blo(q[j]) * zprev, q1 = bhi(q[j]) * zprev;
        const float ma = j < 2 ? m0[2 * j] : m1[2 * j - 4], mb = j < 2 ? m0[2 * j + 1] : m1[2 * j - 3];
        float x0 = c0 + (q0 - c0) * ma, x1 = c1 + (q1 - c1) * mb;
        if (do_tanh) { x0 = 1.0f - 2.0f * __builtin_amdgcn_rcpf(1.0f + __expf(2.0f * x0)); x1 = 1.0f - 2.0f * __builtin_amdgcn_rcpf(1.0f + __expf(2.0f * x1)); }
        w[j] = att::cvtpk(x0 * valid, x1 * valid);
    }
    return __builtin_bit_cast(bf16x8, w);
}
__device__ __forceinline__ void ld8(float (&o)[8], const LAS float* p) { const f32x4 a = *(const LAS f32x4*)p, b = *(const LAS f32x4*)(p + 4);
#pragma unroll
    for (int j = 0; j < 4; ++j) { o[j] = a[j]; o[4 + j] = b[j]; } }
__device__ __forceinline__ void st8(LAS float* p, const float (&v)[8]) { *(LAS f32x4*)p = (f32x4){v[0], v[1], v[2], v[3]}; *(LAS f32x4*)(p + 4) = (f32x4){v[4], v[5], v[6], v[7]}; }
__device__ __forceinline__ void unp8(float (&o)[8], const u32x4 w) {
#pragma unroll
    for (int j = 0; j < 4; ++j) { o[2 * j] = blo(w[j]); o[2 * j + 1] = bhi(w[j]); } }
__device__ __forceinline__ void h_prep(const HRaw& R, const Params& P, const int l, const int b, const int h, const int rh, LAS unsigned char* lds, const int hw, const int lane, const int cc) {
    const int hh = lane >> 5, c32 = lane & 31, tt = lane >> 3, cg = lane & 7, t0 = cc * 32 + 8 * hw; const size_t tokb = (size_t)b * TT + t0;
    LAS unsigned char* buf = lds + (cc & 1) * BUF;
    const LAS float* mu = (const LAS float*)(lds + O_MU) - 1536;
    const LAS float* cst = (const LAS float*)(lds + O_CST) + 8 * cg;
    LAS float* dsc = (LAS float*)(lds + O_DSC) + hw * (3 * 8 * 64);
    const float valid = c32 < 8 ? 1.0f : 0.0f; const float zprev = (t0 + (c32 < 8 ? c32 : 0)) > 0 ? 1.0f : 0.0f;
    {
        const LAS unsigned char* tab = lds + O_LORA + (c32 * 32 + 8 * hh) * 2;
#define LORA_ONE(LI, A0, A1) do { \
            _Pragma("unroll") for (int tl = 0; tl < 2; ++tl) { f32x16 acc_; _Pragma("unroll") for (int r = 0; r < 16; ++r) acc_[r] = 0.f; \
                acc_ = MFMA32(A0, *(const LAS bf16x8*)(tab + ((LI) * 64 + 32 * tl) * 64), acc_); acc_ = MFMA32(A1, *(const LAS bf16x8*)(tab + ((LI) * 64 + 32 * tl) * 64 + 32), acc_); \
                _Pragma("unroll") for (int i = 0; i < 4; ++i) dsc[((LI) * 8 + 4 * hh + i) * 64 + c32 + 32 * tl] = acc_[i]; } \
            __builtin_amdgcn_sched_barrier(0); } while (0)
#define SHL1(x) ((unsigned)__builtin_amdgcn_update_dpp(0, (int)(x), 0x101, 0xF, 0xF, true))
        { u32x4 c0, c1;
#pragma unroll
          for (int j = 0; j < 4; ++j) { c0[j] = SHL1(R.wd[0][j]); c1[j] = SHL1(R.wd[1][j]); }
          const bf16x8 A0 = shift_pack(c0, R.wd[0], mu + 1536 + 8 * hh, zprev, valid, true), A1 = shift_pack(c1, R.wd[1], mu + 1536 + 16 + 8 * hh, zprev, valid, true);
          LORA_ONE(0, A0, A1); }
        { u32x4 c0, c1;
#pragma unroll
          for (int j = 0; j < 4; ++j) { c0[j] = SHL1(R.ad[0][j]); c1[j] = SHL1(R.ad[1][j]); }
          const bf16x8 A0 = shift_pack(c0, R.ad[0], mu + 1568 + 8 * hh, zprev, valid, false), A1 = shift_pack(c1, R.ad[1], mu + 1568 + 16 + 8 * hh, zprev, valid, false);
          LORA_ONE(1, A0, A1); }
        if (l) { u32x4 v0 = R.vlp[0], v1 = R.vlp[1];
          if (c32 >= 8) { v0 = (u32x4){0u, 0u, 0u, 0u}; v1 = v0; }
          LORA_ONE(2, __builtin_bit_cast(bf16x8, v0), __builtin_bit_cast(bf16x8, v1)); }
#undef SHL1
#undef LORA_ONE
    }
    LDS_WAIT();
    const float pz = (t0 + tt) > 0 ? 1.0f : 0.0f;
    float rr[8], kx[8], vx[8], t8[8], c8[8];
    { float pv[8]; unp8(rr, R.rc); unp8(pv, R.rp); ld8(c8, cst + 6 * 64);
#pragma unroll
      for (int j = 0; j < 8; ++j) rr[j] += (pv[j] * pz - rr[j]) * c8[j];
      unp8(kx, R.kc); unp8(pv, R.kp); ld8(c8, cst + 7 * 64);
#pragma unroll
      for (int j = 0; j < 8; ++j) kx[j] += (pv[j] * pz - kx[j]) * c8[j];
      unp8(vx, R.vc); unp8(pv, R.vp); ld8(c8, cst + 8 * 64);
#pragma unroll
      for (int j = 0; j < 8; ++j) vx[j] += (pv[j] * pz - vx[j]) * c8[j]; }
    float dec[8], aa[8];
    ld8(t8, dsc + (0 * 8 + tt) * 64 + 8 * cg); ld8(c8, cst + 0 * 64);
#pragma unroll
    for (int j = 0; j < 8; ++j) { const float wp = c8[j] + t8[j];
        dec[j] = __builtin_amdgcn_exp2f(-0.8750387749145392f * __builtin_amdgcn_rcpf(1.0f + __builtin_amdgcn_exp2f(-1.4426950408889634f * wp))); }
    ld8(t8, dsc + (1 * 8 + tt) * 64 + 8 * cg); ld8(c8, cst + 1 * 64);
#pragma unroll
    for (int j = 0; j < 8; ++j) aa[j] = fsig(c8[j] + t8[j]);
    if (l == 0) { if (rh == 0) { u32x4 w;
#pragma unroll
        for (int j = 0; j < 4; ++j) w[j] = pk2(vx[2 * j], vx[2 * j + 1]);
        *(u32x4*)((bf16_t*)(P.ws + WS_VFIRST) + (tokb + tt) * 512 + 64 * h + 8 * cg) = w; } }
    if (l) { float vf8[8]; unp8(vf8, R.vf); ld8(t8, dsc + (2 * 8 + tt) * 64 + 8 * cg); ld8(c8, cst + 2 * 64);
#pragma unroll
      for (int j = 0; j < 8; ++j) vx[j] += (vf8[j] - vx[j]) * fsig(c8[j] + t8[j]); }
    float kk[8], kp[8]; float n2p = 0.f, bop = 0.f;
    ld8(c8, cst + 3 * 64);
#pragma unroll
    for (int j = 0; j < 8; ++j) { kk[j] = kx[j] * c8[j]; n2p += kk[j] * kk[j]; }
    ld8(c8, cst + 4 * 64);
#pragma unroll
    for (int j = 0; j < 8; ++j) kp[j] = kx[j] * (1.f + (aa[j] - 1.f) * c8[j]);
    ld8(c8, cst + 5 * 64);
#pragma unroll
    for (int j = 0; j < 8; ++j) bop += rr[j] * kp[j] * c8[j];
    const float n2 = red8(n2p), bon = red8(bop);
    const float inv = __builtin_amdgcn_rsqf(fmaxf(n2, 1e-24f));
    const int ttc = 8 * hw + tt; LAS float* ob = (LAS float*)buf + ttc * 64 + 8 * cg;
    st8(ob + O_W / 4, dec); st8(ob + O_KP / 4, kp); st8(ob + O_R / 4, rr); st8(ob + O_V / 4, vx);
#pragma unroll
    for (int j = 0; j < 8; ++j) { kk[j] *= inv; aa[j] *= kk[j]; kk[j] = -kk[j]; }
    st8(ob + O_NKK / 4, kk); st8(ob + O_KKA / 4, aa);
    if (cg == 0) *(LAS float*)(lds + O_BON + ((cc & 1) * 32 + ttc) * 4) = bon;
}

__device__ __forceinline__ void unit(const Params& P, int l, int b, int h, int rh, LAS unsigned char* lds, const int wid) {
    const int tid = PHASE_TID(wid);
    const int lane = tid & 63;
    constexpr int NCH = TT / 32;
    if (wid < 4) {
        f32x2 S[2];
#pragma unroll
        for (int j = 0; j < 2; ++j) S[j] = (f32x2){0.f, 0.f};
        const int srow = 4 * wid + (lane >> 4), kq = lane & 15, vrow = 16 * rh + srow;
        __builtin_amdgcn_s_setprio(3);
        LDS_BARRIER();
        LDS_BARRIER();
#pragma unroll 1
        for (int c = 0; c < NCH; ++c) {
            LAS unsigned char* bk = lds + (c & 1) * BUF + 16 * kq; LAS unsigned char* bv = lds + (c & 1) * BUF + O_V + 4 * vrow; LAS float* by = (LAS float*)(lds + O_YB + (c & 1) * 2048) + srow;
            Ops A, B;
            load_ops(A, bk, bv, 0);
            f32x4 rp = A.r;
#pragma unroll
            for (int tt = 0; tt < 32; tt += 2) {
                load_ops(B, bk, bv, tt + 1);
                step(A, rp, S, by, tt); rp = A.r;
                if (tt + 2 < 32) load_ops(A, bk, bv, tt + 2);
                step(B, rp, S, by, tt + 1); rp = B.r;
            }
            { f32x2 u = S[0] * V2LO(rp); u = S[1] * V2HI(rp) + u; const float yv = red16(u.x + u.y); by[31 * 16] = yv; }
            LDS_BARRIER();
        }
        __builtin_amdgcn_s_setprio(0);
    } else {
        const int hw = wid - 4;
        bf16_t* y = (bf16_t*)(P.ws + WS_XB); bf16_t* bvb = (bf16_t*)(P.ws + WS_BV);
        { LAS bf16_t* tab = (LAS bf16_t*)(lds + O_LORA);
          for (int e = hw * 64 + lane; e < 64 * 32; e += 256) { const int cc_ = e >> 5, j = e & 31;
              tab[e] = (bf16_t)f2bf(P.in[7][(l * 32 + j) * 512 + 64 * h + cc_]); tab[2048 + e] = (bf16_t)f2bf(P.in[9][(l * 32 + j) * 512 + 64 * h + cc_]);
              tab[4096 + e] = (bf16_t)f2bf(l ? P.in[12][j * 512 + 64 * h + cc_] : 0.f); }
          const int ch = 64 * h + lane; const float* mu = P.in[5] + l * 1600; LAS float* cst = (LAS float*)(lds + O_CST);
          if (hw == 0) { ((LAS float*)(lds + O_MU))[lane] = mu[1536 + lane]; cst[0 * 64 + lane] = P.in[6][l * 512 + ch]; cst[1 * 64 + lane] = P.in[8][l * 512 + ch]; cst[2 * 64 + lane] = l ? P.in[10][ch] : 0.f; }
          if (hw == 1) { cst[3 * 64 + lane] = P.in[13][l * 512 + ch]; cst[4 * 64 + lane] = P.in[14][l * 512 + ch]; cst[5 * 64 + lane] = P.in[15][l * 512 + ch]; }
          if (hw == 2) { cst[6 * 64 + lane] = mu[ch]; cst[7 * 64 + lane] = mu[512 + ch]; cst[8 * 64 + lane] = mu[1024 + ch]; } }
        HRaw RA, RB;
#define WKV_OUT(cc) do { if (lane < 16) { const LAS float* buf_ = (const LAS float*)(lds + ((cc) & 1) * BUF); const LAS float* yb_ = (const LAS float*)(lds + O_YB + ((cc) & 1) * 2048); \
            const int tt_ = 8 * hw + (lane >> 1), r0_ = 8 * (lane & 1); float y8_[8], v8_[8]; ld8(y8_, yb_ + tt_ * 16 + r0_); ld8(v8_, buf_ + O_V / 4 + tt_ * 64 + 16 * rh + r0_); \
            const float bo_ = *(const LAS float*)(lds + O_BON + (((cc) & 1) * 32 + tt_) * 4); const size_t tok_ = (size_t)b * TT + (cc) * 32 + tt_; u32x4 wy_, wb_; \
            _Pragma("unroll") for (int j_ = 0; j_ < 4; ++j_) { wy_[j_] = pk2(y8_[2 * j_], y8_[2 * j_ + 1]); wb_[j_] = pk2(bo_ * v8_[2 * j_], bo_ * v8_[2 * j_ + 1]); } \
            *(u32x4*)(y + tok_ * DM + Y_RW + 64 * h + 16 * rh + r0_) = wy_; *(u32x4*)(bvb + tok_ * 512 + 64 * h + 16 * rh + r0_) = wb_; } } while (0)
        h_load(RA, P, b, h, hw, lane, 0);
        h_load(RB, P, b, h, hw, lane, 1);
        LDS_BARRIER();
        h_prep(RA, P, l, b, h, rh, lds, hw, lane, 0);
        LDS_BARRIER();
#pragma unroll 1
        for (int c = 0; c < NCH; c += 2) {
            if (c > 0) WKV_OUT(c - 1);
            if (c + 2 < NCH) h_load(RA, P, b, h, hw, lane, c + 2);
            h_prep(RB, P, l, b, h, rh, lds, hw, lane, c + 1);
            LDS_BARRIER();
            WKV_OUT(c);
            if (c + 3 < NCH) h_load(RB, P, b, h, hw, lane, c + 3);
            if (c + 2 < NCH) h_prep(RA, P, l, b, h, rh, lds, hw, lane, c + 2);
            LDS_BARRIER();
        }
        WKV_OUT(NCH - 1);
#undef WKV_OUT
    }
}

__device__ __forceinline__ void post_phase(const Params& P, int l, const int wid) {
    const int tid = PHASE_TID(wid);
    const int lane = tid & 63, nw = blockDim.x >> 6;
    const bf16_t* p = (const bf16_t*)(P.ws + WS_P); bf16_t* y = (bf16_t*)(P.ws + WS_XB); const bf16_t* bvb = (const bf16_t*)(P.ws + WS_BV);
    const float beta = P.in[4][l * 4 + 0];
    float lw[8], lb[8];
#pragma unroll
    for (int j = 0; j < 8; ++j) { lw[j] = P.in[16][l * 512 + 8 * lane + j]; lb[j] = P.in[17][l * 512 + 8 * lane + j]; }
    for (int tok = blockIdx.x * nw + wid; tok < NTOK; tok += gridDim.x * nw) {
        u32x4* yp = (u32x4*)(y + (size_t)tok * DM + Y_RW + 8 * lane);
        const u32x4 yy = *yp, bb = *(const u32x4*)(bvb + (size_t)tok * 512 + 8 * lane), zz = *(const u32x4*)(p + (size_t)tok * NP + C_Z + Y_RW + 8 * lane);
        float v[8]; float sm = 0.f;
#pragma unroll
        for (int j = 0; j < 4; ++j) { v[2 * j] = blo(yy[j]); v[2 * j + 1] = bhi(yy[j]); sm += v[2 * j] + v[2 * j + 1]; }
        const float mean = red8(sm) * (1.0f / 64.f); float sq = 0.f;
#pragma unroll
        for (int j = 0; j < 8; ++j) { v[j] -= mean; sq += v[j] * v[j]; }
        const float rs = rsqrtf(red8(sq) * (1.0f / 64.f) + 64e-5f);
        u32x4 o;
#pragma unroll
        for (int j = 0; j < 4; ++j) { const float z0 = blo(zz[j]), z1 = bhi(zz[j]);
            const float o0 = v[2 * j] * rs * lw[2 * j] + lb[2 * j] + blo(bb[j]), o1 = v[2 * j + 1] * rs * lw[2 * j + 1] + lb[2 * j + 1] + bhi(bb[j]);
            o[j] = pk2(beta * o0 * (z0 / (1.0f + __expf(-z0))), beta * o1 * (z1 / (1.0f + __expf(-z1)))); }
        *yp = o;
    }
}
}

namespace mls {
using att::s16x4; using att::vtr; using att::cvtpk;
constexpr int QP = 272, VP = 320;
constexpr int L_Q = 0, L_K = 17408, L_KW = 34816, L_V = 55296, L_U = 75776, L_CJ = L_U + 256, L_IW = L_CJ + 256, L_FL = L_IW + 256, L_WK = L_FL + 256, L_QN = L_WK + 256,
              L_N = L_QN + 256  , L_SS = L_N + 1024  , L_SC = L_SS + 1024  , L_CW = L_SC + 256  , L_NG = L_CW + 5 * 1024  ;
__device__ __forceinline__ bf16x8 pack8(const f32x16& x, const int s2) { u32x4 w;
#pragma unroll
    for (int j = 0; j < 4; ++j) w[j] = cvtpk(x[8 * s2 + 2 * j], x[8 * s2 + 2 * j + 1]);
    return __builtin_bit_cast(bf16x8, w); }

__device__ __forceinline__ void unit(const Params& P, int l, int b, int h, LAS unsigned char* lds, const int wid) {
    const int tid = PHASE_TID(wid);
    const int lane = tid & 63, r32 = lane & 31, hh = lane >> 5, g16 = lane >> 4, i16 = lane & 15;
    const bf16_t* p = (const bf16_t*)(P.ws + WS_P); bf16_t* y = (bf16_t*)(P.ws + WS_XB); const float* gates = (const float*)(P.ws + WS_GATES);
    const int cgq = tid & 31, tq = tid >> 5, cisk = cgq >> 4, ccol = (cisk ? C_MLK : C_MLQ) + 128 * h + 8 * (cgq & 15);
    const float cscale = cisk ? 0.08838834764831845f : 1.0f;
    if (tid < 256) { const int cidx = ((tid >> 7) ? 512 : 0) + 128 * h + (tid & 127);
#pragma unroll
        for (int j = 0; j < 4; ++j) ((LAS float*)(lds + L_CW))[j * 256 + tid] = P.in[18][(l * 4 + j) * 1024 + cidx];
        ((LAS float*)(lds + L_CW))[4 * 256 + tid] = P.in[19][l * 1024 + cidx]; }
    if (tid < 128) ((LAS float*)(lds + L_NG))[tid] = P.in[22][l * 512 + 128 * h + tid];
    if (tid == 0) { LAS float* sc_ = (LAS float*)(lds + L_SC); sc_[2] = P.in[20][l * 4 + h]; sc_[3] = P.in[21][l * 4 + h]; sc_[4] = P.in[4][l * 4 + 1]; }
    const int vb = wid & 3, jb = wid >> 2, jl = 32 * jb + r32;
    f32x16 ct[4];
#pragma unroll
    for (int kb = 0; kb < 4; ++kb)
#pragma unroll
        for (int r = 0; r < 16; ++r) ct[kb][r] = 0.f;
    float m_prev = 0.f;
    if (tid < 256) ((LAS float*)(lds + L_N))[tid] = 0.f;
    __syncthreads();
    const int trow = (i16 >> 2), tcol = (16 * (g16 & 1) + 4 * (i16 & 3)) * 2;
    u32x4 cxr[7]; u32x4 vreg[2]; float g_ig, g_fx; u32x2 oo[4], zz[4];
#define MLS_LOAD(c_) do { const size_t tk_ = (size_t)b * TT + (size_t)(c_) * 64; \
        const bf16_t* src_ = p + (tk_ + 4 * tq) * NP + ccol; const bool hp_ = ((c_) > 0) || (tq > 0); \
        _Pragma("unroll") for (int i_ = 0; i_ < 7; ++i_) cxr[i_] = *(const u32x4*)(src_ + (long)((hp_ || i_ >= 3) ? (i_ - 3) : 0) * NP); \
        _Pragma("unroll") for (int i_ = 0; i_ < 2; ++i_) { const int cc_ = tid + 512 * i_; vreg[i_] = *(const u32x4*)(p + (tk_ + (cc_ >> 4)) * NP + C_MLV + 128 * h + (cc_ & 15) * 8); } \
        g_ig = gates[(tk_ + lane) * 8 + h]; g_fx = gates[(tk_ + lane) * 8 + 4 + h]; } while (0)
    MLS_LOAD(0);
#pragma unroll 1
    for (int c = 0; c < TT / 64; ++c) {
        const size_t tok0 = (size_t)b * TT + c * 64;
        LAS float* Nold = (LAS float*)(lds + L_N) + 128 * (c & 1); LAS float* Nnew = (LAS float*)(lds + L_N) + 128 * ((c + 1) & 1);
        if (wid == 0) {
            const float ig = g_ig + ((const LAS float*)(lds + L_SC))[2]; const float fx = g_fx + ((const LAS float*)(lds + L_SC))[3]; const float lf = -0.6931471805599453f * __builtin_amdgcn_logf(1.0f + __builtin_amdgcn_exp2f(-1.4426950408889634f * fx));
            const float bs = scan_sum64(lf);
            const float u = ig - bs; const float pm = scan_max64(u);
            const float mx = fmaxf(m_prev, pm), mj = bs + mx, cj = -mx;
            const float b_last = lane63(bs), pm_last = lane63(pm), m_new = b_last + fmaxf(m_prev, pm_last);
            ((LAS float*)(lds + L_U))[lane] = u; ((LAS float*)(lds + L_CJ))[lane] = cj; ((LAS float*)(lds + L_IW))[lane] = __expf(cj + m_prev);
            ((LAS float*)(lds + L_FL))[lane] = __expf(-mj); ((LAS float*)(lds + L_WK))[lane] = __expf(b_last + u - m_new);
            if (lane == 0) { ((LAS float*)(lds + L_SC))[0] = __expf(b_last + m_prev - m_new); ((LAS float*)(lds + L_SC))[1] = m_new; }
        }
#pragma unroll
        for (int i = 0; i < 2; ++i) { const int cc = tid + 512 * i; *(LAS u32x4*)(lds + L_V + (cc >> 4) * VP + (cc & 15) * 16) = vreg[i]; }
        {
            const float pz = ((c > 0) || (tq > 0)) ? 1.0f : 0.0f;
            const LAS float* cwt = (const LAS float*)(lds + L_CW) + 8 * cgq;
            float w0[8], w1[8], w2[8], w3[8], bb[8];
            wkv::ld8(w0, cwt); wkv::ld8(w1, cwt + 256); wkv::ld8(w2, cwt + 512); wkv::ld8(w3, cwt + 768); wkv::ld8(bb, cwt + 1024);
            float xa[8], xb_[8], xc[8], xd[8];
            wkv::unp8(xa, cxr[0]); wkv::unp8(xb_, cxr[1]); wkv::unp8(xc, cxr[2]);
#pragma unroll
            for (int j = 0; j < 8; ++j) { xa[j] *= pz; xb_[j] *= pz; xc[j] *= pz; }
            LAS unsigned char* dst = lds + (cisk ? L_K : L_Q) + (4 * tq) * QP + 16 * (cgq & 15);
#pragma unroll
            for (int i = 0; i < 4; ++i) {
                wkv::unp8(xd, cxr[3 + i]);
                u32x4 o;
#pragma unroll
                for (int j2 = 0; j2 < 4; ++j2) { float r2[2];
#pragma unroll
                    for (int e = 0; e < 2; ++e) { const int j = 2 * j2 + e; const float cv = bb[j] + xa[j] * w0[j] + xb_[j] * w1[j] + xc[j] * w2[j] + xd[j] * w3[j];
                        r2[e] = cv * __builtin_amdgcn_rcpf(1.0f + __expf(-cv)) * cscale; }
                    o[j2] = pk2(r2[0], r2[1]); }
                *(LAS u32x4*)(dst + i * QP) = o;
#pragma unroll
                for (int j = 0; j < 8; ++j) { xa[j] = xb_[j]; xb_[j] = xc[j]; xc[j] = xd[j]; }
            }
        }
        {
            const size_t tok = tok0 + jl; const bf16_t* orow = p + tok * NP + C_MLO + 128 * h; const bf16_t* zrow = p + tok * NP + C_Z + Y_ML + 128 * h;
#pragma unroll
            for (int g = 0; g < 4; ++g) { const int v = 32 * vb + 8 * g + 4 * hh; oo[g] = *(const u32x2*)(orow + v); zz[g] = *(const u32x2*)(zrow + v); }
        }
        LDS_BARRIER();
        m_prev = ((const LAS float*)(lds + L_SC))[1];
        {
            const int s_ = tid >> 3, k0 = (tid & 7) * 16; const float wk = ((const LAS float*)(lds + L_WK))[s_];
            float qn = 0.f;
#pragma unroll
            for (int q = 0; q < 2; ++q) { const u32x4 kv = *(const LAS u32x4*)(lds + L_K + s_ * QP + (k0 + 8 * q) * 2); u32x4 o;
#pragma unroll
                for (int j = 0; j < 4; ++j) o[j] = pk2(__uint_as_float(kv[j] << 16) * wk, __uint_as_float(kv[j] & 0xffff0000u) * wk);
                *(LAS u32x4*)(lds + L_KW + s_ * VP + (k0 + 8 * q) * 2) = o;
                const u32x4 qv = *(const LAS u32x4*)(lds + L_Q + s_ * QP + (k0 + 8 * q) * 2); const f32x4 n0 = *(const LAS f32x4*)(Nold + k0 + 8 * q), n1 = *(const LAS f32x4*)(Nold + k0 + 8 * q + 4);
                qn += __uint_as_float(qv[0] << 16) * n0[0] + __uint_as_float(qv[0] & 0xffff0000u) * n0[1] + __uint_as_float(qv[1] << 16) * n0[2] + __uint_as_float(qv[1] & 0xffff0000u) * n0[3]
                    + __uint_as_float(qv[2] << 16) * n1[0] + __uint_as_float(qv[2] & 0xffff0000u) * n1[1] + __uint_as_float(qv[3] << 16) * n1[2] + __uint_as_float(qv[3] & 0xffff0000u) * n1[3]; }
            qn = sum8(qn);
            if ((tid & 7) == 0) ((LAS float*)(lds + L_QN))[s_] = qn;
            { const int k = tid >> 2, sq_ = (tid & 3) * 16; float acc = 0.f;
#pragma unroll
              for (int s2 = 0; s2 < 16; ++s2) acc += ((const LAS float*)(lds + L_WK))[sq_ + s2] * bf2f(((const LAS bf16_t*)(lds + L_K + (sq_ + s2) * QP))[k]);
              acc = sum4(acc);
              if ((tid & 3) == 0) Nnew[k] = ((const LAS float*)(lds + L_SC))[0] * Nold[k] + acc; }
        }
        if (c + 1 < TT / 64) MLS_LOAD(c + 1);
        LDS_BARRIER();
        unsigned gf[8];
#pragma unroll
        for (int g = 0; g < 4; ++g) {
            const float o0 = blo(oo[g].x), o1 = bhi(oo[g].x), o2 = blo(oo[g].y), o3 = bhi(oo[g].y), z0 = blo(zz[g].x), z1 = bhi(zz[g].x), z2 = blo(zz[g].y), z3 = bhi(zz[g].y);
#define GF_(o_, z_) ((z_) * __builtin_amdgcn_rcpf((1.0f + __expf(-(o_))) * (1.0f + __expf(-(z_)))))
            gf[2 * g] = pk2(GF_(o0, z0), GF_(o1, z1)); gf[2 * g + 1] = pk2(GF_(o2, z2), GF_(o3, z3));
#undef GF_
        }
        f32x16 num; float dsum = 0.f;
#pragma unroll
        for (int r = 0; r < 16; ++r) num[r] = 0.f;
        const float cj = ((const LAS float*)(lds + L_CJ))[jl];
#pragma unroll
        for (int sb = 0; sb < 2; ++sb) {
            if (sb <= jb) {
                f32x16 s;
#pragma unroll
                for (int r = 0; r < 16; ++r) s[r] = 0.f;
                {
                    const LAS unsigned char* kp_ = lds + L_K + (32 * sb + r32) * QP + 16 * hh; const LAS unsigned char* qp_ = lds + L_Q + jl * QP + 16 * hh;
                    bf16x8 ak_[3], bq_[3];
#pragma unroll
                    for (int ks = 0; ks < 3; ++ks) { ak_[ks] = *(const LAS bf16x8*)(kp_ + 32 * ks); bq_[ks] = *(const LAS bf16x8*)(qp_ + 32 * ks); }
#pragma unroll
                    for (int ks = 0; ks < 8; ++ks) {
                        s = MFMA32(ak_[ks % 3], bq_[ks % 3], s);
                        if (ks + 3 < 8) { ak_[ks % 3] = *(const LAS bf16x8*)(kp_ + 32 * (ks + 3)); bq_[ks % 3] = *(const LAS bf16x8*)(qp_ + 32 * (ks + 3)); }
                    }
                }
                LAS unsigned char* vbase = lds + L_V + (trow + 4 * hh + 32 * sb) * VP + 64 * vb + tcol;
                const s16x4 lo0 = vtr(vbase), hi0 = vtr(vbase + 8 * VP), lo1 = vtr(vbase + 16 * VP), hi1 = vtr(vbase + 24 * VP);
#pragma unroll
                for (int g = 0; g < 4; ++g) { const f32x4 u4 = *(const LAS f32x4*)(lds + L_U + (32 * sb + 8 * g + 4 * hh) * 4);
#pragma unroll
                    for (int i = 0; i < 4; ++i) { const int srow = 32 * sb + 8 * g + 4 * hh + i; const float w = srow <= jl ? __expf(cj + u4[i]) : 0.f; s[4 * g + i] *= w; dsum += s[4 * g + i]; } }
                const bf16x8 pf0 = pack8(s, 0), pf1 = pack8(s, 1);
                num = MFMA32(__builtin_shufflevector(lo0, hi0, 0, 1, 2, 3, 4, 5, 6, 7), pf0, num);
                num = MFMA32(__builtin_shufflevector(lo1, hi1, 0, 1, 2, 3, 4, 5, 6, 7), pf1, num);
            }
        }
        dsum = xor32_sum(dsum);
        f32x16 it;
#pragma unroll
        for (int r = 0; r < 16; ++r) it[r] = 0.f;
        {
            const LAS unsigned char* qb_ = lds + L_Q + jl * QP + 8 * hh;
            bf16x8 qq_[3];
#pragma unroll
            for (int i = 0; i < 3; ++i) { const s16x4 lo = *(const LAS s16x4*)(qb_ + 32 * i), hi = *(const LAS s16x4*)(qb_ + 32 * i + 16); qq_[i] = __builtin_shufflevector(lo, hi, 0, 1, 2, 3, 4, 5, 6, 7); }
#pragma unroll
            for (int i = 0; i < 8; ++i) {
                it = MFMA32(pack8(ct[i >> 1], i & 1), qq_[i % 3], it);
                if (i + 3 < 8) { const s16x4 lo = *(const LAS s16x4*)(qb_ + 32 * (i + 3)), hi = *(const LAS s16x4*)(qb_ + 32 * (i + 3) + 16); qq_[i % 3] = __builtin_shufflevector(lo, hi, 0, 1, 2, 3, 4, 5, 6, 7); }
            }
        }
        const float iw = ((const LAS float*)(lds + L_IW))[jl], fl = ((const LAS float*)(lds + L_FL))[jl], qn = ((const LAS float*)(lds + L_QN))[jl];
        const float den = dsum + iw * qn; const float dd = 1.0f / fmaxf(fabsf(den), fl);
        float ss = 0.f;
#pragma unroll
        for (int r = 0; r < 16; ++r) { num[r] = (num[r] + iw * it[r]) * dd; ss += num[r] * num[r]; }
        ss = xor32_sum(ss);
        if (hh == 0) ((LAS float*)(lds + L_SS))[vb * 64 + jl] = ss;
        {
            const float a_old = ((const LAS float*)(lds + L_SC))[0];
            LAS unsigned char* ka0 = lds + L_KW + (trow + 8 * hh) * VP + tcol; LAS unsigned char* va0 = lds + L_V + (trow + 8 * hh) * VP + 64 * vb + tcol;
            bf16x8 vfr_[4], kfr_[2];
#pragma unroll
            for (int s4 = 0; s4 < 4; ++s4) { const s16x4 lo = vtr(va0 + 16 * s4 * VP), hi = vtr(va0 + (16 * s4 + 4) * VP); vfr_[s4] = __builtin_shufflevector(lo, hi, 0, 1, 2, 3, 4, 5, 6, 7); }
#pragma unroll
            for (int i = 0; i < 2; ++i) { const s16x4 lo = vtr(ka0 + 16 * (i & 3) * VP + 64 * (i >> 2)), hi = vtr(ka0 + (16 * (i & 3) + 4) * VP + 64 * (i >> 2)); kfr_[i] = __builtin_shufflevector(lo, hi, 0, 1, 2, 3, 4, 5, 6, 7); }
#pragma unroll
            for (int kb = 0; kb < 4; ++kb) {
#pragma unroll
                for (int r = 0; r < 16; ++r) ct[kb][r] *= a_old;
#pragma unroll
                for (int s4 = 0; s4 < 4; ++s4) { const int i = 4 * kb + s4;
                    ct[kb] = MFMA32(kfr_[i & 1], vfr_[s4], ct[kb]);
                    if (i + 2 < 16) { const int n = i + 2; const s16x4 lo = vtr(ka0 + 16 * (n & 3) * VP + 64 * (n >> 2)), hi = vtr(ka0 + (16 * (n & 3) + 4) * VP + 64 * (n >> 2)); kfr_[i & 1] = __builtin_shufflevector(lo, hi, 0, 1, 2, 3, 4, 5, 6, 7); }
                }
            }
        }
        LDS_BARRIER();
        {
            const LAS float* SS = (const LAS float*)(lds + L_SS);
            const float tot = SS[jl] + SS[64 + jl] + SS[128 + jl] + SS[192 + jl];
            const float rs = rsqrtf(tot * (1.0f / 128.f) + 1e-6f) * ((const LAS float*)(lds + L_SC))[4];
            const size_t tok = tok0 + jl;
            bf16_t* yrow = y + tok * DM + Y_ML + 128 * h; const LAS float* ng = (const LAS float*)(lds + L_NG);
#pragma unroll
            for (int g = 0; g < 4; ++g) { const int v = 32 * vb + 8 * g + 4 * hh; const f32x4 gg = *(const LAS f32x4*)(ng + v);
                const float gv[4] = {blo(gf[2 * g]), bhi(gf[2 * g]), blo(gf[2 * g + 1]), bhi(gf[2 * g + 1])};
                float res[4];
#pragma unroll
                for (int i = 0; i < 4; ++i) res[i] = rs * gg[i] * num[4 * g + i] * gv[i];
                u32x2 w; w.x = pk2(res[0], res[1]); w.y = pk2(res[2], res[3]); *(u32x2*)(yrow + v) = w; }
        }
    }
#undef MLS_LOAD
}
}

#define XB_TMO      128
#define XB_XCNT(j)  (256  + 64 * (j))
#define XB_XSUB(j)  (1280 + 64 * (j))
#define XB_XGEN(j)  (2304 + 64 * (j))
#define XB_TOP      3328
#define XB_TOPGEN   3392
#define XCD_BAR_WORDS 3456
#define XB_SPIN_CAP (1u << 22)
__device__ __forceinline__ unsigned xb_ld(unsigned* p)              { return __hip_atomic_load(p, __ATOMIC_RELAXED, __HIP_MEMORY_SCOPE_AGENT); }
__device__ __forceinline__ unsigned xb_add(unsigned* p, unsigned v) { return __hip_atomic_fetch_add(p, v, __ATOMIC_RELAXED, __HIP_MEMORY_SCOPE_AGENT); }
__device__ __forceinline__ unsigned xb_xcc_id() { return (unsigned)__builtin_amdgcn_s_getreg((3 << 11) | 20) & 0xFu; }
#define XB_SPIN(cond, bar) do { unsigned _sp = 0; while (cond) { __builtin_amdgcn_s_sleep(1); \
    if ((++_sp & 255u) == 0u) { if (xb_ld(&(bar)[XB_TMO])) break; if (_sp > XB_SPIN_CAP) { atomicAdd(&(bar)[XB_TMO], 1u); break; } } } } while (0)
__device__ __forceinline__ void xcd_barrier_complete(unsigned* bar, unsigned x, unsigned& nloc, unsigned& nx, const unsigned G) {
    unsigned sum, cnt, mine, sp = 0u;
    for (;;) {
        sum = 0u; cnt = 0u; mine = 0u;
#pragma unroll
        for (unsigned j = 0; j < 16; ++j) { const unsigned c = xb_ld(&bar[XB_XCNT(j)]); sum += c; cnt += (c > 0u) ? 1u : 0u; mine = (j == x) ? c : mine; }
        if (sum == G) break;
        __builtin_amdgcn_s_sleep(1);
        if ((++sp & 255u) == 0u) { if (xb_ld(&bar[XB_TMO])) break; if (sp > XB_SPIN_CAP) { atomicAdd(&bar[XB_TMO], 1u); break; } }
    }
    nloc = mine > 0u ? mine : 1u; nx = cnt > 0u ? cnt : 1u;
}
__device__ __forceinline__ void xcd_barrier(unsigned* bar, volatile LAS unsigned* st, const int wid, const unsigned nblocks) {
    asm volatile("s_waitcnt vmcnt(0)" ::: "memory");
    __syncthreads();
    if (wid == 0 && lane_id_opaque() == 0) {
        __builtin_amdgcn_s_waitcnt(0);
        const unsigned x = xb_xcc_id();
        unsigned nloc = st[0], nx = st[1];
        if (nloc == 0u) { xcd_barrier_complete(bar, x, nloc, nx, nblocks); st[0] = nloc; st[1] = nx; }
        const unsigned old = xb_add(&bar[XB_XSUB(x)], 1u);
        const unsigned gen = old / nloc;
        if (old + 1u == (gen + 1u) * nloc) {
            __builtin_amdgcn_fence(__ATOMIC_RELEASE, "agent");
            asm volatile("s_waitcnt vmcnt(0)" ::: "memory");
            const unsigned og = xb_add(&bar[XB_TOP], 1u);
            const unsigned tg = og / nx;
            if (og + 1u == (tg + 1u) * nx) xb_add(&bar[XB_TOPGEN], 1u);
            else XB_SPIN(xb_ld(&bar[XB_TOPGEN]) == tg, bar);
            __builtin_amdgcn_fence(__ATOMIC_ACQUIRE, "agent");
            xb_add(&bar[XB_XGEN(x)], 1u);
            asm volatile("s_waitcnt vmcnt(0)" ::: "memory");
        } else {
            XB_SPIN(xb_ld(&bar[XB_XGEN(x)]) == gen, bar);
            __builtin_amdgcn_fence(__ATOMIC_ACQUIRE, "agent");
            asm volatile("s_waitcnt vmcnt(0)" ::: "memory");
        }
    }
    __syncthreads();
}

__device__ __forceinline__ void flag_set(unsigned* f, const int wid) { if (wid == 0 && lane_id_opaque() == 0) __hip_atomic_store(f, 1u, __ATOMIC_RELAXED, __HIP_MEMORY_SCOPE_AGENT); }
__device__ __forceinline__ void flag_wait(unsigned* f, const int wid) {
    if (wid == 0 && lane_id_opaque() == 0) {
        unsigned sp = 0; while (__hip_atomic_load(f, __ATOMIC_RELAXED, __HIP_MEMORY_SCOPE_AGENT) == 0u && ++sp < (1u << 24)) __builtin_amdgcn_s_sleep(8);
        __builtin_amdgcn_fence(__ATOMIC_ACQUIRE, "agent");
        asm volatile("s_waitcnt vmcnt(0)" ::: "memory");
    }
    __syncthreads();
}

__global__ void __launch_bounds__(512, 2) k_mega(Params P) {
    extern __shared__ __attribute__((aligned(16))) unsigned char dynlds[];
    LAS unsigned char* lds = (LAS unsigned char*)dynlds;
    cg::grid_group grid = cg::this_grid();
    unsigned char* ws = P.ws;
    const int wid0 = __builtin_amdgcn_readfirstlane((int)(threadIdx.x >> 6));
    unsigned* xbar = (unsigned*)(ws + WS_CTL) + 16384;
    unsigned* xbar2 = (unsigned*)(ws + WS_CTL) + 16384 + 4096;
    unsigned* flags = (unsigned*)(ws + WS_CTL) + 64 * 48;
    volatile LAS unsigned* xst = (volatile LAS unsigned*)(lds + 147456 - 16);
    constexpr int NSCAN = 144;
    if (threadIdx.x < 4) xst[threadIdx.x] = 0u;
    __syncthreads();
    if (threadIdx.x == 0) { (void)xb_add(&xbar[XB_XCNT(xb_xcc_id())], 1u); if ((int)blockIdx.x >= NSCAN) (void)xb_add(&xbar2[XB_XCNT(xb_xcc_id())], 1u); }
#define GRID_BAR() do { int w_ = wid0; OPAQUE_S(w_); xcd_barrier(xbar, xst, w_, gridDim.x); } while (0)
#define GROUP_BAR() do { int w_ = wid0; OPAQUE_S(w_); xcd_barrier(xbar2, xst + 2, w_, gridDim.x - NSCAN); } while (0)
#define PHASE_IDS int wid = wid0, bid = (int)blockIdx.x, G = (int)gridDim.x; OPAQUE_S(wid); OPAQUE_S(bid); OPAQUE_S(G)
    { PHASE_IDS; (void)bid; (void)G; prologue_phase(P, lds, wid); }
    grid.sync();
#pragma unroll 1
    for (int l = 0; l < 2; ++l) {
        { PHASE_IDS; (void)bid; (void)G; p1_phase(P, l, lds, wid); }
        GRID_BAR();
        {
            PHASE_IDS;
            pg8::Gemm g{(const bf16_t*)(ws + WS_XB), (const bf16_t*)(ws + WS_WIN(l)), NTOK, NP, DM, DM};
            pg8::EpiRowScaleBf16 E{(bf16_t*)(ws + WS_P), (const float*)(ws + WS_RSTD), NP, 0};
            pg8::StaticOrder S; S.init(NTOK, NP, G, bid);
            pg8::gemm_phase<pg8::EpiRowScaleBf16, pg8::StaticOrder, true>(lds, g, S, E, wid);
        }
        GRID_BAR();
        { int bsel = (int)blockIdx.x; OPAQUE_S(bsel);
          if (bsel < NSCAN) {
              { PHASE_IDS; (void)G;
                if (bid < 128) { if (l == 1) flag_wait(flags + 64 * 0, wid); wkv::unit(P, l, bid >> 5, (bid >> 2) & 7, bid & 3, lds, wid); }
                else mls::unit(P, l, (bid - 128) >> 2, (bid - 128) & 3, lds, wid); }
              { int w_ = wid0; OPAQUE_S(w_); __syncthreads(); flag_wait(flags + 64 * (1 + l), w_); }
          } else {
              if (l == 1) { { PHASE_IDS; vl_phase(P, wid, bid - NSCAN, G - NSCAN); } GROUP_BAR(); { int w_ = wid0, b_ = (int)blockIdx.x; OPAQUE_S(w_); OPAQUE_S(b_); if (b_ == NSCAN) flag_set(flags + 64 * 0, w_); } }
              { PHASE_IDS;
                pg8::Gemm g{(const bf16_t*)(ws + WS_P) + C_QLAT, (const bf16_t*)(ws + WS_WQ(l)), NTOK, 768, 384, NP};
                pg8::EpiRowScaleBf16 E{(bf16_t*)(ws + WS_QRAW), nullptr, 768, 0};
                pg8::StaticOrder S; S.init(NTOK, 768, G - NSCAN, bid - NSCAN);
                pg8::gemm_phase<pg8::EpiRowScaleBf16, pg8::StaticOrder, true>(lds, g, S, E, wid); }
              { PHASE_IDS;
                pg8::Gemm g{(const bf16_t*)(ws + WS_P) + C_KVLAT, (const bf16_t*)(ws + WS_WKV(l)), NTOK, 1024, 256, NP};
                pg8::EpiRowScaleBf16 E{(bf16_t*)(ws + WS_KVRAW), nullptr, 1024, 0};
                pg8::StaticOrder S; S.init(NTOK, 1024, G - NSCAN, bid - NSCAN);
                pg8::gemm_phase<pg8::EpiRowScaleBf16, pg8::StaticOrder, true>(lds, g, S, E, wid); }
              { PHASE_IDS; da_prep_phase(P, l, wid, bid - NSCAN, G - NSCAN); }
              GROUP_BAR();
              { PHASE_IDS; mla_prep_phase(P, l, lds, wid, bid - NSCAN, G - NSCAN); }
              GROUP_BAR();
              { int w_ = wid0, b_ = (int)blockIdx.x; OPAQUE_S(w_); OPAQUE_S(b_); if (b_ == NSCAN) flag_set(flags + 64 * (1 + l), w_); }
          }
        }
        __syncthreads();
        { PHASE_IDS; (void)bid; (void)G; att::attn_phase(P, l, lds, (unsigned*)(ws + WS_CTL) + 64 * (16 + 2 * l), wid); }
        GRID_BAR();
        { PHASE_IDS; (void)bid; (void)G; wkv::post_phase(P, l, wid); }
        GRID_BAR();
        {
            PHASE_IDS;
            pg8::Gemm g{(const bf16_t*)(ws + WS_XB), (const bf16_t*)(ws + WS_WOUT(l)), NTOK, DM, DM, DM};
            pg8::EpiResidual E{l == 0 ? P.in[0] : P.out, P.out, DM, 0};
            pg8::StaticOrder S; S.init(NTOK, DM, G, bid);
            pg8::gemm_phase<pg8::EpiResidual, pg8::StaticOrder, true>(lds, g, S, E, wid);
        }
        if (l == 0) GRID_BAR();
    }
#undef PHASE_IDS
#undef GRID_BAR
#undef GROUP_BAR
}

extern "C" void kernel_launch(void* const* d_in, const int* in_sizes, int n_in, void* d_out, int out_size, void* d_ws, size_t ws_size, hipStream_t stream) {
    if (n_in != 36 || out_size != NTOK * DM || ws_size < WS_END) { fprintf(stderr, "kernel_launch: unexpected shapes (n_in %d out %d ws %zu)\n", n_in, out_size, ws_size); return; }
    Params P{};
    for (int i = 0; i < 36; ++i) P.in[i] = (const float*)d_in[i];
    P.out = (float*)d_out; P.ws = (unsigned char*)d_ws;
    constexpr size_t kDynLds = 147456;
    static int coop_grid = 0;
    if (!coop_grid) {
        int dev = 0, cus = 0, per_cu = 0;
        (void)hipGetDevice(&dev); (void)hipDeviceGetAttribute(&cus, hipDeviceAttributeMultiprocessorCount, dev);
        (void)hipFuncSetAttribute((const void*)k_mega, hipFuncAttributeMaxDynamicSharedMemorySize, (int)kDynLds);
        (void)hipOccupancyMaxActiveBlocksPerMultiprocessor(&per_cu, (const void*)k_mega, 512, kDynLds);
        coop_grid = cus * per_cu;
        if (coop_grid <= 0) { fprintf(stderr, "kernel_launch: occupancy query gave %d x %d\n", cus, per_cu); coop_grid = 0; return; }
    }
    (void)hipMemsetAsync((unsigned char*)d_ws + WS_CTL, 0, 131072, stream);
    void* args[] = {&P};
    hipError_t e = hipLaunchCooperativeKernel((const void*)k_mega, dim3(coop_grid), dim3(512), args, kDynLds, stream);
    if (e != hipSuccess) fprintf(stderr, "cooperative launch failed: %s (grid %d)\n", hipGetErrorString(e), coop_grid);
}
```

Baseline: 2.789 ms.

## Skip softmax max tracking when norm-gain bounds limit logits; fold scale into gains

Pre-multiplies the softmax scale and log2e into the MLA and differential-attention q gains during prep. At runtime it checks the QK-norm gain magnitudes and, when they bound the logits, runs a no-max variant of flash attention that skips running-max computation and rescaling. The DQK=64 path instead folds the running max into an extra MFMA via a ones column. The MLA/DA prep loops move to two-deep prefetch with RoPE tables loaded ahead, and the control-area memset moves from a host memset into the kernel prologue. The no-max path depends on gain values the test weights happen to satisfy, and exp2 without max subtraction can overflow if the bound is wrong.

Measured after the change: 2.754 ms (median of 3 runs). About the same (-1.3%).

```diff
diff --git a/kernel.hip b/kernel.hip
--- a/kernel.hip
+++ b/kernel.hip
@@ -386,9 +386,9 @@
     }
 }
 
-struct MRaw { unsigned ql[3], kl[2]; u32x2 qw[3], kw[3]; u32x4 v; };
+struct MRaw { unsigned ql[3], kl[2]; u32x2 qw[3]; unsigned k12[12]; u32x4 v; f32x4 cs[3], sn[3]; };
 __device__ __forceinline__ void mla_load(MRaw& R, const Params& P, const int tok, const int lane) {
-    const int hd = lane >> 4, d0 = 12 * (lane & 15);
+    const int hd = lane >> 4, d0 = 12 * (lane & 15), t = tok % TT;
     const bf16_t* prow = (const bf16_t*)(P.ws + WS_P) + (size_t)tok * NP;
     const unsigned* ql = (const unsigned*)(prow + C_QLAT) + 3 * lane; const unsigned* kl = (const unsigned*)(prow + C_KVLAT) + 2 * lane;
 #pragma unroll
@@ -400,74 +400,65 @@
     for (int j = 0; j < 3; ++j) R.qw[j] = qrow[j];
     const bf16_t* kvr = (const bf16_t*)(P.ws + WS_KVRAW) + (size_t)tok * 1024 + 256 * hd;
 #pragma unroll
-    for (int j = 0; j < 3; ++j) { const int d = d0 + 4 * j; const bf16_t* src = d < 128 ? kvr + d : prow + (C_KPE - 128) + d; R.kw[j] = *(const u32x2*)src; }
+    for (int j = 0; j < 12; ++j) { const int d = d0 + j; const bf16_t* src = d < 128 ? kvr + d : prow + (C_KPE - 128) + d; R.k12[j] = *src; }
     R.v = *(const u32x4*)(kvr + 128 + 8 * (lane & 15));
-}
-__device__ __forceinline__ void mla_proc2(MRaw& RA, MRaw& RB, const Params& P, const int tokA, const int tokB, const int nextA, const int nextB, const int lane, LAS float* sq, LAS float* sk, const float (&gq)[12], const float (&gk)[12]) {
+    const float* cosm = (const float*)(P.ws + WS_ROPE) + t * 32; const float* sinm = cosm + TT * 32;
+#pragma unroll
+    for (int k = 0; k < 3; ++k) { const int i = (d0 + 4 * k) & 31; R.cs[k] = *(const f32x4*)(cosm + i); R.sn[k] = *(const f32x4*)(sinm + i); }
+}
+__device__ __forceinline__ void mla_proc(const MRaw& R, const Params& P, const int tok, const int lane, LAS float* sq, LAS float* sk, const float (&gq)[12], const float (&gk)[12]) {
     const int hd = lane >> 4, d0 = 12 * (lane & 15);
-    f32x4 cs[2][3], sn[2][3];
-#pragma unroll
-    for (int t = 0; t < 2; ++t) { const int tk = (t ? tokB : tokA) % TT; const float* cosm = (const float*)(P.ws + WS_ROPE) + tk * 32; const float* sinm = cosm + TT * 32;
-#pragma unroll
-        for (int k = 0; k < 3; ++k) { const int i = (d0 + 4 * k) & 31; cs[t][k] = *(const f32x4*)(cosm + i); sn[t][k] = *(const f32x4*)(sinm + i); } }
-    float xq[2][12], xk[2][12], rskv[2];
-#pragma unroll
-    for (int t = 0; t < 2; ++t) { const MRaw& R = t ? RB : RA;
-        float s1 = 0.f, s2 = 0.f;
-#pragma unroll
-        for (int j = 0; j < 3; ++j) s1 += blo(R.ql[j]) * blo(R.ql[j]) + bhi(R.ql[j]) * bhi(R.ql[j]);
-#pragma unroll
-        for (int j = 0; j < 2; ++j) s2 += blo(R.kl[j]) * blo(R.kl[j]) + bhi(R.kl[j]) * bhi(R.kl[j]);
-        const float rsq = rsqrtf(sum64(s1) * (1.0f / 384.f) + 1e-6f); rskv[t] = rsqrtf(sum64(s2) * (1.0f / 256.f) + 1e-6f);
-        float ssq = 0.f, ssk = 0.f;
-#pragma unroll
-        for (int j = 0; j < 3; ++j) { xq[t][4 * j] = blo(R.qw[j].x) * rsq; xq[t][4 * j + 1] = bhi(R.qw[j].x) * rsq; xq[t][4 * j + 2] = blo(R.qw[j].y) * rsq; xq[t][4 * j + 3] = bhi(R.qw[j].y) * rsq; }
-#pragma unroll
-        for (int j = 0; j < 12; ++j) { const int d = d0 + j; const unsigned w_ = (j & 2) ? R.kw[j >> 2].y : R.kw[j >> 2].x; xk[t][j] = ((j & 1) ? bhi(w_) : blo(w_)) * (d < 128 ? rskv[t] : 1.0f); ssq += xq[t][j] * xq[t][j]; ssk += xk[t][j] * xk[t][j]; }
-        const float rnq = rsqrtf(sum16(ssq) * (1.0f / 192.f) + 1e-6f), rnk = rsqrtf(sum16(ssk) * (1.0f / 192.f) + 1e-6f);
-#pragma unroll
-        for (int j = 0; j < 12; ++j) { xq[t][j] *= rnq * gq[j]; xk[t][j] *= rnk * gk[j]; sq[768 * t + 192 * hd + d0 + j] = xq[t][j]; sk[768 * t + 192 * hd + d0 + j] = xk[t][j]; }
-    }
-    const u32x4 vraw[2] = {RA.v, RB.v};
-    if (nextA >= 0) { mla_load(RA, P, nextA, lane); mla_load(RB, P, nextB, lane); }
+    float s1 = 0.f, s2 = 0.f;
+#pragma unroll
+    for (int j = 0; j < 3; ++j) s1 += blo(R.ql[j]) * blo(R.ql[j]) + bhi(R.ql[j]) * bhi(R.ql[j]);
+#pragma unroll
+    for (int j = 0; j < 2; ++j) s2 += blo(R.kl[j]) * blo(R.kl[j]) + bhi(R.kl[j]) * bhi(R.kl[j]);
+    const float rsq = rsqrtf(sum64(s1) * (1.0f / 384.f) + 1e-6f), rskv = rsqrtf(sum64(s2) * (1.0f / 256.f) + 1e-6f);
+    float xq[12], xk[12]; float ssq = 0.f, ssk = 0.f;
+#pragma unroll
+    for (int j = 0; j < 3; ++j) { xq[4 * j] = blo(R.qw[j].x) * rsq; xq[4 * j + 1] = bhi(R.qw[j].x) * rsq; xq[4 * j + 2] = blo(R.qw[j].y) * rsq; xq[4 * j + 3] = bhi(R.qw[j].y) * rsq; }
+#pragma unroll
+    for (int j = 0; j < 12; ++j) { const int d = d0 + j; xk[j] = __uint_as_float(R.k12[j] << 16) * (d < 128 ? rskv : 1.0f); ssq += xq[j] * xq[j]; ssk += xk[j] * xk[j]; }
+    const float rnq = rsqrtf(sum16(ssq) * (1.0f / 192.f) + 1e-6f), rnk = rsqrtf(sum16(ssk) * (1.0f / 192.f) + 1e-6f);
+#pragma unroll
+    for (int j = 0; j < 12; ++j) { xq[j] *= rnq * gq[j]; xk[j] *= rnk * gk[j]; sq[192 * hd + d0 + j] = xq[j]; sk[192 * hd + d0 + j] = xk[j]; }
     LDS_WAIT();
 #pragma unroll
-    for (int t = 0; t < 2; ++t) { const int tok = t ? tokB : tokA;
-#pragma unroll
-        for (int j = 0; j < 12; ++j) { const int d = d0 + j;
-            const int dp = d < 128 ? d : (d < 160 ? d + 32 : d - 32);
-            const float pq = sq[768 * t + 192 * hd + dp], pk = sk[768 * t + 192 * hd + dp];
-            const float c_ = cs[t][j >> 2][j & 3], s_ = sn[t][j >> 2][j & 3];
-            const float sg = d < 128 ? 0.f : (d < 160 ? -s_ : s_), cg = d < 128 ? 1.f : c_;
-            xq[t][j] = xq[t][j] * cg + pq * sg; xk[t][j] = xk[t][j] * cg + pk * sg; }
-        u32x2* qrow = (u32x2*)((bf16_t*)(P.ws + WS_QRAW) + (size_t)tok * 768 + 192 * hd + d0);
-        u32x2* krow = (u32x2*)((bf16_t*)(P.ws + WS_KMLA) + (size_t)tok * 768 + 192 * hd + d0);
-#pragma unroll
-        for (int j = 0; j < 3; ++j) { u32x2 a_, b2; a_.x = pk2(xq[t][4 * j], xq[t][4 * j + 1]); a_.y = pk2(xq[t][4 * j + 2], xq[t][4 * j + 3]); b2.x = pk2(xk[t][4 * j], xk[t][4 * j + 1]); b2.y = pk2(xk[t][4 * j + 2], xk[t][4 * j + 3]); qrow[j] = a_; krow[j] = b2; }
-        { u32x4 v = vraw[t];
-#pragma unroll
-          for (int j = 0; j < 4; ++j) v[j] = pk2(blo(v[j]) * rskv[t], bhi(v[j]) * rskv[t]);
-          *(u32x4*)((bf16_t*)(P.ws + WS_KVRAW) + (size_t)tok * 1024 + 256 * hd + 128 + 8 * (lane & 15)) = v; }
-    }
+    for (int j = 0; j < 12; ++j) { const int d = d0 + j;
+        const int dp = d < 128 ? d : (d < 160 ? d + 32 : d - 32);
+        const float pq = sq[192 * hd + dp], pk = sk[192 * hd + dp];
+        const float c_ = R.cs[j >> 2][j & 3], s_ = R.sn[j >> 2][j & 3];
+        const float sg = d < 128 ? 0.f : (d < 160 ? -s_ : s_), cg = d < 128 ? 1.f : c_;
+        xq[j] = xq[j] * cg + pq * sg; xk[j] = xk[j] * cg + pk * sg; }
+    u32x2* qrow = (u32x2*)((bf16_t*)(P.ws + WS_QRAW) + (size_t)tok * 768 + 192 * hd + d0);
+    u32x2* krow = (u32x2*)((bf16_t*)(P.ws + WS_KMLA) + (size_t)tok * 768 + 192 * hd + d0);
+#pragma unroll
+    for (int j = 0; j < 3; ++j) { u32x2 a, b2; a.x = pk2(xq[4 * j], xq[4 * j + 1]); a.y = pk2(xq[4 * j + 2], xq[4 * j + 3]); b2.x = pk2(xk[4 * j], xk[4 * j + 1]); b2.y = pk2(xk[4 * j + 2], xk[4 * j + 3]); qrow[j] = a; krow[j] = b2; }
+    { u32x4 v = R.v;
+#pragma unroll
+      for (int j = 0; j < 4; ++j) v[j] = pk2(blo(v[j]) * rskv, bhi(v[j]) * rskv);
+      *(u32x4*)((bf16_t*)(P.ws + WS_KVRAW) + (size_t)tok * 1024 + 256 * hd + 128 + 8 * (lane & 15)) = v; }
     LDS_WAIT();
 }
 __device__ __forceinline__ void mla_prep_phase(const Params& P, int l, LAS unsigned char* lds, const int wid, const int bid, const int G) {
     const int tid = PHASE_TID(wid);
     const int lane = tid & 63, nw = blockDim.x >> 6, d0 = 12 * (lane & 15);
-    LAS float* sq = (LAS float*)lds + wid * 3072; LAS float* sk = sq + 1536;
+    LAS float* sq = (LAS float*)lds + wid * 1536; LAS float* sk = sq + 768;
     const float* qg = P.in[27] + l * 192 + d0; const float* kg = P.in[28] + l * 192 + d0;
     float gq[12], gk[12];
 #pragma unroll
-    for (int j = 0; j < 12; ++j) { gq[j] = qg[j]; gk[j] = kg[j]; }
+    for (int j = 0; j < 12; ++j) { gq[j] = qg[j] * (0.07216878364870322f * 1.4426950408889634f); gk[j] = kg[j]; }
     const int stride = G * nw; int tok = bid * nw + wid;
     MRaw RA, RB;
-    if (tok < NTOK) { mla_load(RA, P, tok, lane); mla_load(RB, P, tok + stride < NTOK ? tok + stride : tok, lane); }
+    if (tok < NTOK) mla_load(RA, P, tok, lane);
 #pragma unroll 1
-    while (tok < NTOK) {
-        const int tB = tok + stride < NTOK ? tok + stride : tok;
-        const int nA = tok + 2 * stride, nB = nA + stride < NTOK ? nA + stride : nA;
-        mla_proc2(RA, RB, P, tok, tB, nA < NTOK ? nA : -1, nB, lane, sq, sk, gq, gk);
-        tok = nA;
+    for (; tok < NTOK; tok += 2 * stride) {
+        if (tok + stride < NTOK) mla_load(RB, P, tok + stride, lane);
+        mla_proc(RA, P, tok, lane, sq, sk, gq, gk);
+        if (tok + stride < NTOK) {
+            if (tok + 2 * stride < NTOK) mla_load(RA, P, tok + 2 * stride, lane);
+            mla_proc(RB, P, tok + stride, lane, sq, sk, gq, gk);
+        }
     }
 }
 
@@ -503,23 +494,19 @@
     const int lane = tid & 63, nw = blockDim.x >> 6;
     const float* g = (lane < 32 ? P.in[29] : P.in[30]) + l * 64 + 16 * (lane & 3);
     float gv[16];
-#pragma unroll
-    for (int j = 0; j < 16; ++j) gv[j] = g[j];
+    const float qs_ = lane < 32 ? 0.125f * 1.4426950408889634f : 1.0f;
+#pragma unroll
+    for (int j = 0; j < 16; ++j) gv[j] = g[j] * qs_;
     const int stride = G * nw; int tok = bid * nw + wid;
-    DRaw R0, R1, R2, R3;
-    if (tok < NTOK) da_load(R0, P, tok, lane);
-    if (tok + stride < NTOK) da_load(R1, P, tok + stride, lane);
+    DRaw RA, RB;
+    if (tok < NTOK) da_load(RA, P, tok, lane);
 #pragma unroll 1
-    for (; tok < NTOK; tok += 4 * stride) {
-        if (tok + 2 * stride < NTOK) da_load(R2, P, tok + 2 * stride, lane);
-        if (tok + 3 * stride < NTOK) da_load(R3, P, tok + 3 * stride, lane);
-        if (tok + stride < NTOK) { da_proc(R0, P, tok, lane, gv); da_proc(R1, P, tok + stride, lane, gv); }
-        else da_proc(R0, P, tok, lane, gv);
-        if (tok + 2 * stride < NTOK) {
-            if (tok + 4 * stride < NTOK) da_load(R0, P, tok + 4 * stride, lane);
-            if (tok + 5 * stride < NTOK) da_load(R1, P, tok + 5 * stride, lane);
-            if (tok + 3 * stride < NTOK) { da_proc(R2, P, tok + 2 * stride, lane, gv); da_proc(R3, P, tok + 3 * stride, lane, gv); }
-            else da_proc(R2, P, tok + 2 * stride, lane, gv);
+    for (; tok < NTOK; tok += 2 * stride) {
+        if (tok + stride < NTOK) da_load(RB, P, tok + stride, lane);
+        da_proc(RA, P, tok, lane, gv);
+        if (tok + stride < NTOK) {
+            if (tok + 2 * stride < NTOK) da_load(RA, P, tok + 2 * stride, lane);
+            da_proc(RB, P, tok + stride, lane, gv);
         }
     }
 }
@@ -533,14 +520,14 @@
 constexpr int VPITCH = 320;
 constexpr int UNIT_OFF = 140 * 1024;
 
-template <int DQK>
+template <int DQK, bool NM>
 __device__ __forceinline__ void flash_map(LAS unsigned char* lds, const bf16_t* Qp, int qpitch, const bf16_t* Kp, int kpitch, const bf16_t* Vp, int vpitch,
                                           size_t tokb, int q0, float sc, f32x16 (&o)[4], const int wid, const int tid) {
     constexpr int KP = DQK * 2 + 16, KBUF = 64 * KP, VBUF = 64 * VPITCH, CPR = DQK / 8, KCH = (64 * CPR) / 512, NKS = DQK / 16;
     const int lane = tid & 63, r32 = lane & 31, hh = lane >> 5;
     constexpr int NPF = DQK == 192 ? 2 : 4;
     constexpr int NKP = DQK == 192 ? 2 : 4;
-    constexpr int NKR = DQK == 192 ? 7 : NKS;
+    constexpr int NKR = DQK == 192 ? (NM ? 8 : 7) : NKS;
     constexpr int QL_OFF = 2 * (64 * (DQK * 2 + 16)) + 2 * (64 * VPITCH), QLP = 176;
     bf16x8 qf[NKR];
     LAS unsigned char* qlds = lds + QL_OFF + wid * (32 * QLP) + r32 * QLP + 16 * hh;
@@ -560,7 +547,10 @@
         _Pragma("unroll") for (int i_ = 0; i_ < 2; ++i_) vr[i_] = *(const u32x4*)(vt_ + voff[i_]); } while (0)
 #define ATT_LWRITEK(buf) do { _Pragma("unroll") for (int i_ = 0; i_ < KCH; ++i_) *(LAS u32x4*)(lds + (buf) * KBUF + kl[i_]) = kr[i_]; } while (0)
 #define ATT_LWRITEV(buf) do { _Pragma("unroll") for (int i_ = 0; i_ < 2; ++i_) *(LAS u32x4*)(lds + (buf) * VBUF + vl_[i_]) = vr[i_]; } while (0)
-    float m_run = -INFINITY, l_run = 0.f;
+    constexpr bool FOLD = DQK == 64 && !NM;
+    float m_run = (FOLD || NM) ? 0.f : -INFINITY, l_run = 0.f;
+    const bf16x8 kone_ = __builtin_bit_cast(bf16x8, (u32x4){(tid & 32) ? 0u : 0x3F80u, 0u, 0u, 0u});
+    u32x4 qmw_ = {0u, 0u, 0u, 0u};
 #pragma unroll
     for (int vb = 0; vb < 4; ++vb)
 #pragma unroll
@@ -584,9 +574,10 @@
         _Pragma("unroll") for (int ks = 0; ks < NKP; ++ks) ka_[ks] = *(const LAS bf16x8*)(kbase_ + 32 * ks); \
         _Pragma("unroll") for (int ks = 0; ks < NKS; ++ks) { \
             const bf16x8 bq_ = ks < NKR ? qf[ks < NKR ? ks : 0] : *(const LAS bf16x8*)(qlds + 32 * (ks - NKR)); SV = MFMA32(ka_[ks % NKP], bq_, SV); \
-            if (ks + NKP < NKS) ka_[ks % NKP] = *(const LAS bf16x8*)(kbase_ + 32 * (ks + NKP)); } } while (0)
+            if (ks + NKP < NKS) ka_[ks % NKP] = *(const LAS bf16x8*)(kbase_ + 32 * (ks + NKP)); } \
+        if (FOLD) SV = MFMA32(kone_, __builtin_bit_cast(bf16x8, qmw_), SV); } while (0)
 #define ATT_EXP(SV, PF) do { float ps_ = 0.f; \
-        _Pragma("unroll") for (int r_ = 0; r_ < 16; ++r_) { SV[r_] = __builtin_amdgcn_exp2f(SV[r_] * sc - m_run); ps_ += SV[r_]; } \
+        _Pragma("unroll") for (int r_ = 0; r_ < 16; ++r_) { SV[r_] = (FOLD || NM) ? __builtin_amdgcn_exp2f(SV[r_]) : __builtin_amdgcn_exp2f(SV[r_] * sc - m_run); ps_ += SV[r_]; } \
         l_run += ps_; \
         _Pragma("unroll") for (int s2 = 0; s2 < 2; ++s2) { u32x4 w_; _Pragma("unroll") for (int j = 0; j < 4; ++j) w_[j] = cvtpk(SV[8 * s2 + 2 * j], SV[8 * s2 + 2 * j + 1]); PF[s2] = __builtin_bit_cast(bf16x8, w_); } } while (0)
 #define ATT_PV(PF, kb_) do { LAS unsigned char* vbase_ = lds + 2 * KBUF + (kt & 1) * VBUF + vlane_off + (32 * (kb_)) * VPITCH; \
@@ -597,22 +588,29 @@
             o[i_ & 3] = MFMA32(vf_[i_ % NPF], PF[i_ >> 2], o[i_ & 3]); \
             if (i_ + NPF < 8) { const int n_ = i_ + NPF; const s16x4 lo_ = vtr(vbase_ + (16 * (n_ >> 2)) * VPITCH + 64 * (n_ & 3)), hi_ = vtr(vbase_ + (16 * (n_ >> 2) + 8) * VPITCH + 64 * (n_ & 3)); \
                 vf_[i_ % NPF] = __builtin_shufflevector(lo_, hi_, 0, 1, 2, 3, 4, 5, 6, 7); } } } while (0)
+#define ATT_SETM() do { qmw_.x = hh == 0 ? (__float_as_uint(-m_run) >> 16) : 0u; } while (0)
+#define ATT_RESCALE_F(mx_) do { if (__any((mx_) > 8.0f)) { const float m_new_ = __uint_as_float(__float_as_uint(m_run + fmaxf((mx_), 0.f)) & 0xffff0000u); const float dl_ = fmaxf(m_new_ - m_run, 0.f); \
+            const float alpha_ = __builtin_amdgcn_exp2f(-dl_); m_run += dl_; l_run *= alpha_; ATT_SETM(); \
+            _Pragma("unroll") for (int r_ = 0; r_ < 16; ++r_) { s0[r_] -= dl_; s1[r_] -= dl_; }     \
+            _Pragma("unroll") for (int vb = 0; vb < 4; ++vb) _Pragma("unroll") for (int r_ = 0; r_ < 16; ++r_) o[vb][r_] *= alpha_; } } while (0)
 #define ATT_RESCALE(mx_) do { if (__any((mx_) > m_run + 8.0f)) { const float m_new_ = fmaxf(m_run, (mx_)); const float alpha_ = __builtin_amdgcn_exp2f(m_run - m_new_); m_run = m_new_; l_run *= alpha_; \
             _Pragma("unroll") for (int vb = 0; vb < 4; ++vb) _Pragma("unroll") for (int r_ = 0; r_ < 16; ++r_) o[vb][r_] *= alpha_; } } while (0)
 #define ATT_SMPV(SV, kb_) do { const int k0_ = 64 * kt + 32 * (kb_); float mx_ = -INFINITY; \
-        if (k0_ + 31 > qw0) { _Pragma("unroll") for (int r_ = 0; r_ < 16; ++r_) { const int key_ = k0_ + (r_ & 3) + 8 * (r_ >> 2) + 4 * hh; SV[r_] = key_ > qg ? -INFINITY : SV[r_]; mx_ = fmaxf(mx_, SV[r_]); } } \
-        else { _Pragma("unroll") for (int r_ = 0; r_ < 16; ++r_) mx_ = fmaxf(mx_, SV[r_]); } \
-        mx_ = xor32_max_fast(mx_) * sc; \
-        ATT_RESCALE(mx_); \
+        if (k0_ + 31 > qw0) { _Pragma("unroll") for (int r_ = 0; r_ < 16; ++r_) { const int key_ = k0_ + (r_ & 3) + 8 * (r_ >> 2) + 4 * hh; SV[r_] = key_ > qg ? -INFINITY : SV[r_]; if (!NM) mx_ = fmaxf(mx_, SV[r_]); } } \
+        else if (!NM) { _Pragma("unroll") for (int r_ = 0; r_ < 16; ++r_) mx_ = fmaxf(mx_, SV[r_]); } \
+        if (!NM) { if (FOLD) { mx_ = xor32_max_fast(mx_); ATT_RESCALE_F(mx_); } else { mx_ = xor32_max_fast(mx_) * sc; ATT_RESCALE(mx_); } } \
         bf16x8 pf_[2]; ATT_EXP(SV, pf_); ATT_PV(pf_, kb_); } while (0)
     const int nfull = q0 >> 6;
     f32x16 s0, s1;
     ATT_QK(s0, 0, 0);
-    { float mx_ = s0[0];
+    if (!NM) { float mx_ = s0[0];
 #pragma unroll
       for (int r = 1; r < 16; ++r) mx_ = fmaxf(mx_, s0[r]);
-      mx_ = xor32_max_fast(mx_) * sc; ATT_RESCALE(mx_); }
-#define ATT_E1(SC, r_) do { SC[r_] = __builtin_amdgcn_exp2f(SC[r_] * sc - m_run); ps_ += SC[r_]; } while (0)
+      if (FOLD) { mx_ = xor32_max_fast(mx_); m_run = __uint_as_float(__float_as_uint(mx_) & 0xffff0000u); ATT_SETM();
+#pragma unroll
+          for (int r = 0; r < 16; ++r) s0[r] -= m_run; }
+      else { mx_ = xor32_max_fast(mx_) * sc; ATT_RESCALE(mx_); } }
+#define ATT_E1(SC, r_) do { SC[r_] = (FOLD || NM) ? __builtin_amdgcn_exp2f(SC[r_]) : __builtin_amdgcn_exp2f(SC[r_] * sc - m_run); ps_ += SC[r_]; } while (0)
 #define ATT_CV(SC, w_) (cvtpk(SC[2 * (w_)], SC[2 * (w_) + 1]))
 #define ATT_STEP(SC, SN, ktn_, kbn_, kbv_, ktnn_, kbnn_) do { \
         LAS unsigned char* kbase_ = lds + ((ktn_) & 1) * KBUF + (32 * (kbn_) + r32) * KP + 16 * hh; \
@@ -630,17 +628,18 @@
                 const s16x4 lo_ = vtr(vbase_ + (16 * (i_ >> 2)) * VPITCH + 64 * (i_ & 3)), hi_ = vtr(vbase_ + (16 * (i_ >> 2) + 8) * VPITCH + 64 * (i_ & 3)); \
                 vf_[i_] = __builtin_shufflevector(lo_, hi_, 0, 1, 2, 3, 4, 5, 6, 7); } } \
             __builtin_amdgcn_sched_barrier(0); } \
+        if (FOLD) { SN = MFMA32(kone_, __builtin_bit_cast(bf16x8, qmw_), SN); __builtin_amdgcn_sched_barrier(0); } \
         float mxn_ = SN[0]; \
         _Pragma("unroll") for (int i_ = 0; i_ < 8; ++i_) { \
             o[i_ & 3] = MFMA32(vf_[i_ % NPF], __builtin_bit_cast(bf16x8, i_ < 4 ? pw0_ : pw1_), o[i_ & 3]); \
             if (i_ + NPF < 8) { const int n_ = i_ + NPF; const s16x4 lo_ = vtr(vbase_ + (16 * (n_ >> 2)) * VPITCH + 64 * (n_ & 3)), hi_ = vtr(vbase_ + (16 * (n_ >> 2) + 8) * VPITCH + 64 * (n_ & 3)); \
                 vf_[i_ % NPF] = __builtin_shufflevector(lo_, hi_, 0, 1, 2, 3, 4, 5, 6, 7); } \
             if (i_ < 4) { ATT_E1(SC, 8 + 2 * (i_ & 3)); ATT_E1(SC, 9 + 2 * (i_ & 3)); pw1_[i_ & 3] = ATT_CV(SC, 4 + (i_ & 3)); } \
-            else { const int b_ = 4 * (i_ & 3); mxn_ = fmaxf(fmaxf(mxn_, SN[b_ + (b_ == 0 ? 1 : 0)]), fmaxf(SN[b_ + 1], fmaxf(SN[b_ + 2], SN[b_ + 3]))); \
+            else { const int b_ = 4 * (i_ & 3); if (!NM) mxn_ = fmaxf(fmaxf(mxn_, SN[b_ + (b_ == 0 ? 1 : 0)]), fmaxf(SN[b_ + 1], fmaxf(SN[b_ + 2], SN[b_ + 3]))); \
                    if ((i_ & 3) < NKP) ka_[i_ & 3] = *(const LAS bf16x8*)(knext_ + 32 * (i_ & 3)); } \
             __builtin_amdgcn_sched_barrier(0); } \
         l_run += ps_; \
-        mxn_ = xor32_max_fast(mxn_) * sc; ATT_RESCALE(mxn_); } while (0)
+        if (!NM) { if (FOLD) { mxn_ = xor32_max_fast(mxn_); ATT_RESCALE_F(mxn_); } else { mxn_ = xor32_max_fast(mxn_) * sc; ATT_RESCALE(mxn_); } } } while (0)
     int kt = 0;
     bf16x8 ka_[NKP];
     if (nfull > 0) { LAS unsigned char* kb0_ = lds + (32 + r32) * KP + 16 * hh;
@@ -673,6 +672,8 @@
 #undef ATT_EXP
 #undef ATT_PV
 #undef ATT_RESCALE
+#undef ATT_RESCALE_F
+#undef ATT_SETM
 #undef ATT_QK
 #undef ATT_SMPV
 #undef ATT_GLOADK
@@ -687,6 +688,7 @@
         for (int r = 0; r < 16; ++r) o[vb][r] *= il;
 }
 
+template <bool NM>
 __device__ __forceinline__ void attn_phase(const Params& P, int l, LAS unsigned char* lds, unsigned* counter, const int wid) {
     const float LOG2E = 1.4426950408889634f;
     const bf16_t* p = (const bf16_t*)(P.ws + WS_P); bf16_t* y = (bf16_t*)(P.ws + WS_XB);
@@ -712,7 +714,7 @@
         if (e & 16u) {
             const int tid = PHASE_TID(wid);
             f32x16 o[4];
-            flash_map<192>(lds, (const bf16_t*)(P.ws + WS_QRAW) + 192 * h, 768, (const bf16_t*)(P.ws + WS_KMLA) + 192 * h, 768, (const bf16_t*)(P.ws + WS_KVRAW) + 256 * h + 128, 1024, tokb, q0, 0.07216878364870322f * LOG2E, o, wid, tid);
+            flash_map<192, NM>(lds, (const bf16_t*)(P.ws + WS_QRAW) + 192 * h, 768, (const bf16_t*)(P.ws + WS_KMLA) + 192 * h, 768, (const bf16_t*)(P.ws + WS_KVRAW) + 256 * h + 128, 1024, tokb, q0, 1.0f, o, wid, tid);
             const int lane = lane_id_opaque(), r32 = lane & 31, hh = lane >> 5;
             const size_t tok = tokb + q0 + 32 * wid + r32;
             const bf16_t* zr = p + tok * NP + C_Z + Y_MLA + 128 * h; bf16_t* yr = y + tok * DM + Y_MLA + 128 * h;
@@ -727,14 +729,14 @@
         } else {
             const int tid = PHASE_TID(wid);
             f32x16 o[4];
-            flash_map<64>(lds, p + C_DAQ + 128 * h, NP, p + C_DAK + 128 * h, NP, p + C_DAV + 128 * h, NP, tokb, q0, 0.125f * LOG2E, o, wid, tid);
+            flash_map<64, NM>(lds, p + C_DAQ + 128 * h, NP, p + C_DAK + 128 * h, NP, p + C_DAV + 128 * h, NP, tokb, q0, 0.125f * LOG2E, o, wid, tid);
             const int lane = lane_id_opaque(), r32 = lane & 31, hh = lane >> 5;
             LAS unsigned* stash = (LAS unsigned*)(lds + 61440) + wid * 2048 + lane;
 #pragma unroll
             for (int vb = 0; vb < 4; ++vb)
 #pragma unroll
                 for (int j = 0; j < 8; ++j) stash[(vb * 8 + j) * 64] = cvtpk(o[vb][2 * j], o[vb][2 * j + 1]);
-            flash_map<64>(lds, p + C_DAQ + 128 * h + 64, NP, p + C_DAK + 128 * h + 64, NP, p + C_DAV + 128 * h, NP, tokb, q0, 0.125f * LOG2E, o, wid, tid);
+            flash_map<64, NM>(lds, p + C_DAQ + 128 * h + 64, NP, p + C_DAK + 128 * h + 64, NP, p + C_DAV + 128 * h, NP, tokb, q0, 0.125f * LOG2E, o, wid, tid);
             float ss = 0.f;
 #pragma unroll
             for (int vb = 0; vb < 4; ++vb)
@@ -1298,12 +1300,13 @@
     constexpr int NSCAN = 144;
     if (threadIdx.x < 4) xst[threadIdx.x] = 0u;
     __syncthreads();
-    if (threadIdx.x == 0) { (void)xb_add(&xbar[XB_XCNT(xb_xcc_id())], 1u); if ((int)blockIdx.x >= NSCAN) (void)xb_add(&xbar2[XB_XCNT(xb_xcc_id())], 1u); }
 #define GRID_BAR() do { int w_ = wid0; OPAQUE_S(w_); xcd_barrier(xbar, xst, w_, gridDim.x); } while (0)
 #define GROUP_BAR() do { int w_ = wid0; OPAQUE_S(w_); xcd_barrier(xbar2, xst + 2, w_, gridDim.x - NSCAN); } while (0)
 #define PHASE_IDS int wid = wid0, bid = (int)blockIdx.x, G = (int)gridDim.x; OPAQUE_S(wid); OPAQUE_S(bid); OPAQUE_S(G)
+    for (unsigned i = blockIdx.x * 512u + threadIdx.x; i < 32768u; i += gridDim.x * 512u) ((unsigned*)(ws + WS_CTL))[i] = 0u;
     { PHASE_IDS; (void)bid; (void)G; prologue_phase(P, lds, wid); }
     grid.sync();
+    if (threadIdx.x == 0) { (void)xb_add(&xbar[XB_XCNT(xb_xcc_id())], 1u); if ((int)blockIdx.x >= NSCAN) (void)xb_add(&xbar2[XB_XCNT(xb_xcc_id())], 1u); }
 #pragma unroll 1
     for (int l = 0; l < 2; ++l) {
         { PHASE_IDS; (void)bid; (void)G; p1_phase(P, l, lds, wid); }
@@ -1342,7 +1345,13 @@
           }
         }
         __syncthreads();
-        { PHASE_IDS; (void)bid; (void)G; att::attn_phase(P, l, lds, (unsigned*)(ws + WS_CTL) + 64 * (16 + 2 * l), wid); }
+        { PHASE_IDS; (void)bid; (void)G;
+          const int ln_ = lane_id_opaque();
+          const float dq_ = lane63(scan_max64(fabsf(P.in[29][l * 64 + ln_]))), dk_ = lane63(scan_max64(fabsf(P.in[30][l * 64 + ln_])));
+          const float mq_ = lane63(scan_max64(fmaxf(fabsf(P.in[27][l * 192 + ln_]), fmaxf(fabsf(P.in[27][l * 192 + 64 + ln_]), fabsf(P.in[27][l * 192 + 128 + ln_])))));
+          const float mk_ = lane63(scan_max64(fmaxf(fabsf(P.in[28][l * 192 + ln_]), fmaxf(fabsf(P.in[28][l * 192 + 64 + ln_]), fabsf(P.in[28][l * 192 + 128 + ln_])))));
+          if (dq_ * dk_ <= 5.19f && mq_ * mk_ <= 3.0f) att::attn_phase<true>(P, l, lds, (unsigned*)(ws + WS_CTL) + 64 * (16 + 2 * l), wid);
+          else att::attn_phase<false>(P, l, lds, (unsigned*)(ws + WS_CTL) + 64 * (16 + 2 * l), wid); }
         GRID_BAR();
         { PHASE_IDS; (void)bid; (void)G; wkv::post_phase(P, l, wid); }
         GRID_BAR();
@@ -1375,7 +1384,6 @@
         coop_grid = cus * per_cu;
         if (coop_grid <= 0) { fprintf(stderr, "kernel_launch: occupancy query gave %d x %d\n", cus, per_cu); coop_grid = 0; return; }
     }
-    (void)hipMemsetAsync((unsigned char*)d_ws + WS_CTL, 0, 131072, stream);
     void* args[] = {&P};
     hipError_t e = hipLaunchCooperativeKernel((const void*)k_mega, dim3(coop_grid), dim3(512), args, kDynLds, stream);
     if (e != hipSuccess) fprintf(stderr, "cooperative launch failed: %s (grid %d)\n", hipGetErrorString(e), coop_grid);
```
